# Kernel tuning notes

Measured on AMD Instinct MI355X. Metric: run time of the kernel, lower is better.

Reference implementation:

```python
"""Two layers of a hybrid diffusion / flow-matching backbone over latent tokens with a context prefix.

Each layer uses parallel head groups (Hymba-style). One combined input projection feeds three token mixers:
  A) multi-head latent attention (DeepSeek-V3 style) with low-rank q / kv and a decoupled 2-D axial rotary key,
  B) gated short convolution y = B * conv3(C * h),
  C) 2-D neighbourhood attention (8 x 16 clamped grid window plus a learned relative-position bias).
The head outputs are concatenated into one output projection. The channel mixer is a SwiGLU FFN. Each sub-layer
uses DeepNorm post-normalisation, x <- LN(alpha * x + gate * f(modulate(x))), with adaLN shift / scale / gate
computed from SiLU(c) for latent tokens and from SiLU(c_ctx) for context tokens.
Context tokens pass through the same weights but read only context tokens. Latent tokens read all context tokens
plus their latent keys, in one softmax.

Inputs:  x (BATCH, SEQ, D_MODEL), c (BATCH, D_MODEL), ctx (BATCH, CTX_LEN, D_MODEL), c_ctx (D_MODEL,),
         plus per-layer weights stacked on a leading DEPTH axis.
Output:  latent stream (BATCH, SEQ, D_MODEL).
"""
import jax, jax.numpy as jnp
from jax import lax

D_MODEL = 2048
BATCH = 4
SEQ = 2048
DEPTH = 2

CTX_LEN = 256
GRID_W = 64
MLA_HEADS = 6
MLA_Q_RANK = 512
MLA_KV_RANK = 512
MLA_NOPE = 128
MLA_ROPE = 64
MLA_V = 128
MLA_QK = MLA_NOPE + MLA_ROPE
MLA_OUT = MLA_HEADS * MLA_V
CONV_DIM = 512
CONV_WIDTH = 3
NA_HEADS = 6
NA_HEAD_DIM = 128
NA_DIM = NA_HEADS * NA_HEAD_DIM
NA_WIN_R = 8
NA_WIN_C = 16
MIX_DIM = MLA_OUT + CONV_DIM + NA_DIM
OFF_MLA_Q = 0
OFF_MLA_KV = OFF_MLA_Q + MLA_Q_RANK
OFF_CONV_B = OFF_MLA_KV + MLA_KV_RANK + MLA_ROPE
OFF_CONV_C = OFF_CONV_B + CONV_DIM
OFF_CONV_H = OFF_CONV_C + CONV_DIM
OFF_NA_Q = OFF_CONV_H + CONV_DIM
OFF_NA_K = OFF_NA_Q + NA_DIM
OFF_NA_V = OFF_NA_K + NA_DIM
IN_DIM = OFF_NA_V + NA_DIM
D_FF = -(-8 * D_MODEL // (3 * 256)) * 256
ROPE_THETA = 10000.0
LN_EPS = 1e-6
RMS_EPS = 1e-6
Q_BLOCK = 128
ADA_SCALE = 0.5
DEEPNORM_ALPHA = (2 * DEPTH) ** 0.25
DEEPNORM_BETA = (8 * DEPTH) ** -0.25


def layer_norm(x, g, b):
    xf = x.astype(jnp.float32)
    mu = jnp.mean(xf, axis=-1, keepdims=True)
    var = jnp.mean(jnp.square(xf - mu), axis=-1, keepdims=True)
    return ((xf - mu) * lax.rsqrt(var + LN_EPS) * g + b).astype(x.dtype)


def rms_norm(x, g):
    xf = x.astype(jnp.float32)
    return (xf * lax.rsqrt(jnp.mean(xf * xf, axis=-1, keepdims=True) + RMS_EPS) * g).astype(x.dtype)


def modulate(x, shift, scale):
    return x * (1 + scale) + shift


def heads(z, lo, n_heads, d):
    return z[..., lo:lo + n_heads * d].reshape(*z.shape[:-1], n_heads, d)


def axial_rope_tables(n_tokens, dtype):
    t = jnp.arange(n_tokens)
    row = (t // GRID_W).astype(jnp.float32)
    col = (t % GRID_W).astype(jnp.float32)
    n_freq = MLA_ROPE // 4
    inv = ROPE_THETA ** (-jnp.arange(n_freq, dtype=jnp.float32) / n_freq)
    ar = row[:, None] * inv
    ac = col[:, None] * inv
    ang = jnp.concatenate([ar, ar, ac, ac], axis=-1)
    return jnp.cos(ang).astype(dtype), jnp.sin(ang).astype(dtype)


def apply_axial_rope(x, cos, sin):
    a1, a2, b1, b2 = jnp.split(x, 4, axis=-1)
    rot = jnp.concatenate([-a2, a1, -b2, b1], axis=-1)
    return x * cos + rot * sin


def full_attention(q, k, v):
    scale = q.shape[-1] ** -0.5
    s = jnp.einsum('bqhd,bkhd->bhqk', q, k).astype(jnp.float32) * scale
    p = jax.nn.softmax(s, axis=-1).astype(v.dtype)
    return jnp.einsum('bhqk,bkhd->bqhd', p, v)


def blocked_attention(q, k, v):
    B, S, H, d = q.shape
    nb = S // Q_BLOCK
    qb = jnp.moveaxis(q.reshape(B, nb, Q_BLOCK, H, d), 1, 0)
    o = lax.map(lambda qi: full_attention(qi, k, v), qb)
    return jnp.moveaxis(o, 0, 1).reshape(B, S, H, v.shape[-1])


def mla_queries(z, g_q, w_qb):
    cq = rms_norm(z[..., OFF_MLA_Q:OFF_MLA_Q + MLA_Q_RANK], g_q)
    q = (cq @ w_qb).reshape(*z.shape[:-1], MLA_HEADS, MLA_QK)
    return q[..., :MLA_NOPE], q[..., MLA_NOPE:]


def mla_kv(z, g_kv, w_kvb):
    ckv = rms_norm(z[..., OFF_MLA_KV:OFF_MLA_KV + MLA_KV_RANK], g_kv)
    k_rope = z[..., OFF_MLA_KV + MLA_KV_RANK:OFF_CONV_B]
    kv = (ckv @ w_kvb).reshape(*z.shape[:-1], MLA_HEADS, MLA_NOPE + MLA_V)
    return kv[..., :MLA_NOPE], k_rope, kv[..., MLA_NOPE:]


def mla_keys(k_nope, k_rope):
    kr = jnp.broadcast_to(k_rope[..., None, :], k_nope.shape[:-1] + (MLA_ROPE,))
    return jnp.concatenate([k_nope, kr], axis=-1)


def gated_short_conv(z, w):
    gb = z[..., OFF_CONV_B:OFF_CONV_C]
    gc = z[..., OFF_CONV_C:OFF_CONV_H]
    h = z[..., OFF_CONV_H:OFF_NA_Q]
    u = jnp.pad(gc * h, ((0, 0), (1, 1), (0, 0)))
    y = u[:, :-2] * w[0] + u[:, 1:-1] * w[1] + u[:, 2:] * w[2]
    return gb * y


def neighbourhood_attention(q, k, v, k_ctx, v_ctx, rpb):
    B, S, H, d = q.shape
    rows = S // GRID_W
    kr = min(NA_WIN_R, rows)
    scale = d ** -0.5
    qg = q.reshape(B, rows, GRID_W, H, d)
    kg = k.reshape(B, rows, GRID_W, H, d)
    vg = v.reshape(B, rows, GRID_W, H, d)
    r = jnp.arange(rows)
    r0 = jnp.clip(r - kr // 2, 0, rows - kr)
    row_idx = r0[:, None] + jnp.arange(kr)[None, :]
    k_band = kg[:, row_idx]
    v_band = vg[:, row_idx]
    col = jnp.arange(GRID_W)
    c0 = jnp.clip(col - NA_WIN_C // 2, 0, GRID_W - NA_WIN_C)
    in_win = (col[None, :] >= c0[:, None]) & (col[None, :] < c0[:, None] + NA_WIN_C)
    dr = row_idx - r[:, None] + NA_WIN_R - 1
    dc = jnp.clip(col[None, :] - col[:, None], 1 - NA_WIN_C, NA_WIN_C - 1) + NA_WIN_C - 1
    bias = rpb[:, dr[:, None, :, None], dc[None, :, None, :]]
    s_loc = jnp.einsum('brqhd,brikhd->bhrqik', qg, k_band).astype(jnp.float32) * scale + bias.astype(jnp.float32)
    s_loc = jnp.where(in_win[:, None, :], s_loc, -jnp.inf)
    s_ctx = jnp.einsum('brqhd,bmhd->bhrqm', qg, k_ctx).astype(jnp.float32) * scale
    s = jnp.concatenate([s_loc.reshape(B, H, rows, GRID_W, kr * GRID_W), s_ctx], axis=-1)
    p = jax.nn.softmax(s, axis=-1).astype(v.dtype)
    p_loc = p[..., :kr * GRID_W].reshape(B, H, rows, GRID_W, kr, GRID_W)
    p_ctx = p[..., kr * GRID_W:]
    o = (jnp.einsum('bhrqik,brikhd->brqhd', p_loc, v_band)
         + jnp.einsum('bhrqm,bmhd->brqhd', p_ctx, v_ctx))
    return o.reshape(B, S, H, d)


def swiglu(x, w_gate, w_up, w_down):
    return (jax.nn.silu(x @ w_gate) * (x @ w_up)) @ w_down


def setup_inputs(seed: int = 0) -> dict:
    key = jax.random.key(seed)
    ks = jax.random.split(key, 24)
    L = DEPTH

    def nrm(k, shape, s):
        return jax.random.normal(k, shape, jnp.float32) * s

    return {
        'x': nrm(ks[0], (BATCH, SEQ, D_MODEL), 1.0),
        'c': nrm(ks[1], (BATCH, D_MODEL), 1.0),
        'ctx': nrm(ks[2], (BATCH, CTX_LEN, D_MODEL), 1.0),
        'c_ctx': nrm(ks[3], (D_MODEL,), 1.0),
        'ada_w': nrm(ks[4], (L, D_MODEL, 6 * D_MODEL), ADA_SCALE * D_MODEL ** -0.5),
        'ada_b': nrm(ks[5], (L, 6 * D_MODEL), 0.02),
        'w_in': nrm(ks[6], (L, D_MODEL, IN_DIM), D_MODEL ** -0.5),
        'mla_q_norm': 1.0 + nrm(ks[7], (L, MLA_Q_RANK), 0.02),
        'mla_wq_b': nrm(ks[8], (L, MLA_Q_RANK, MLA_HEADS * MLA_QK), MLA_Q_RANK ** -0.5),
        'mla_kv_norm': 1.0 + nrm(ks[9], (L, MLA_KV_RANK), 0.02),
        'mla_wkv_b': nrm(ks[10], (L, MLA_KV_RANK, MLA_HEADS * (MLA_NOPE + MLA_V)), MLA_KV_RANK ** -0.5),
        'conv_w': nrm(ks[11], (L, CONV_WIDTH, CONV_DIM), CONV_WIDTH ** -0.5),
        'na_rpb': nrm(ks[12], (L, NA_HEADS, 2 * NA_WIN_R - 1, 2 * NA_WIN_C - 1), 0.1),
        'w_out': nrm(ks[13], (L, MIX_DIM, D_MODEL), DEEPNORM_BETA * MIX_DIM ** -0.5),
        'ln1_g': 1.0 + nrm(ks[14], (L, D_MODEL), 0.02),
        'ln1_b': nrm(ks[15], (L, D_MODEL), 0.02),
        'ffn_w_gate': nrm(ks[16], (L, D_MODEL, D_FF), D_MODEL ** -0.5),
        'ffn_w_up': nrm(ks[17], (L, D_MODEL, D_FF), D_MODEL ** -0.5),
        'ffn_w_down': nrm(ks[18], (L, D_FF, D_MODEL), DEEPNORM_BETA * D_FF ** -0.5),
        'ln2_g': 1.0 + nrm(ks[19], (L, D_MODEL), 0.02),
        'ln2_b': nrm(ks[20], (L, D_MODEL), 0.02),
    }


def reference(x, c, ctx, c_ctx, ada_w, ada_b, w_in, mla_q_norm, mla_wq_b, mla_kv_norm, mla_wkv_b,
              conv_w, na_rpb, w_out, ln1_g, ln1_b, ffn_w_gate, ffn_w_up, ffn_w_down, ln2_g, ln2_b):
    B, S, _ = x.shape
    cos, sin = axial_rope_tables(S, x.dtype)
    h_ctx = ctx
    for l in range(DEPTH):
        last = l == DEPTH - 1
        sh1, sc1, g1, sh2, sc2, g2 = jnp.split(jax.nn.silu(c) @ ada_w[l] + ada_b[l], 6, axis=-1)
        csh1, csc1, cg1, csh2, csc2, cg2 = jnp.split(jax.nn.silu(c_ctx) @ ada_w[l] + ada_b[l], 6, axis=-1)

        z_lat = modulate(x, sh1[:, None], sc1[:, None]) @ w_in[l]
        z_ctx = modulate(h_ctx, csh1, csc1) @ w_in[l]

        qn, qr = mla_queries(z_lat, mla_q_norm[l], mla_wq_b[l])
        kn, kr, v = mla_kv(z_lat, mla_kv_norm[l], mla_wkv_b[l])
        q_lat = jnp.concatenate([qn, apply_axial_rope(qr, cos[:, None, :], sin[:, None, :])], axis=-1)
        k_lat = mla_keys(kn, apply_axial_rope(kr, cos, sin))
        ckn, ckr, cv = mla_kv(z_ctx, mla_kv_norm[l], mla_wkv_b[l])
        k_ctx = mla_keys(ckn, ckr)
        a_lat = blocked_attention(q_lat, jnp.concatenate([k_ctx, k_lat], axis=1),
                                  jnp.concatenate([cv, v], axis=1))

        conv_lat = gated_short_conv(z_lat, conv_w[l])

        nq = heads(z_lat, OFF_NA_Q, NA_HEADS, NA_HEAD_DIM)
        nk = heads(z_lat, OFF_NA_K, NA_HEADS, NA_HEAD_DIM)
        nv = heads(z_lat, OFF_NA_V, NA_HEADS, NA_HEAD_DIM)
        cnk = heads(z_ctx, OFF_NA_K, NA_HEADS, NA_HEAD_DIM)
        cnv = heads(z_ctx, OFF_NA_V, NA_HEADS, NA_HEAD_DIM)
        n_lat = neighbourhood_attention(nq, nk, nv, cnk, cnv, na_rpb[l])

        mix = jnp.concatenate([a_lat.reshape(B, S, MLA_OUT), conv_lat, n_lat.reshape(B, S, NA_DIM)], axis=-1)
        x_new = layer_norm(DEEPNORM_ALPHA * x + g1[:, None] * (mix @ w_out[l]), ln1_g[l], ln1_b[l])
        ffn = swiglu(modulate(x_new, sh2[:, None], sc2[:, None]), ffn_w_gate[l], ffn_w_up[l], ffn_w_down[l])
        x_new = layer_norm(DEEPNORM_ALPHA * x_new + g2[:, None] * ffn, ln2_g[l], ln2_b[l])

        if not last:
            cqn, cqr = mla_queries(z_ctx, mla_q_norm[l], mla_wq_b[l])
            a_ctx = full_attention(jnp.concatenate([cqn, cqr], axis=-1), k_ctx, cv)
            conv_ctx = gated_short_conv(z_ctx, conv_w[l])
            cnq = heads(z_ctx, OFF_NA_Q, NA_HEADS, NA_HEAD_DIM)
            n_ctx = full_attention(cnq, cnk, cnv)
            M = h_ctx.shape[1]
            mix_c = jnp.concatenate([a_ctx.reshape(B, M, MLA_OUT), conv_ctx, n_ctx.reshape(B, M, NA_DIM)], axis=-1)
            hc = layer_norm(DEEPNORM_ALPHA * h_ctx + cg1 * (mix_c @ w_out[l]), ln1_g[l], ln1_b[l])
            ffn_c = swiglu(modulate(hc, csh2, csc2), ffn_w_gate[l], ffn_w_up[l], ffn_w_down[l])
            h_ctx = layer_norm(DEEPNORM_ALPHA * hc + cg2 * ffn_c, ln2_g[l], ln2_b[l])
        x = x_new
    return x
```

## Files before the change

### kernel.hip

```cpp
#include <hip/hip_runtime.h>
#include <hip/hip_cooperative_groups.h>
#include <cstdio>
#include <cstdint>
namespace cg = cooperative_groups;

#define LAS __attribute__((address_space(3)))
typedef unsigned short bf16_t;
typedef short bf16x8 __attribute__((ext_vector_type(8)));
typedef short s16x4 __attribute__((ext_vector_type(4)));
typedef float f32x4 __attribute__((ext_vector_type(4)));
typedef float f32x16 __attribute__((ext_vector_type(16)));
typedef unsigned u32x4 __attribute__((ext_vector_type(4)));
typedef unsigned u32x2 __attribute__((ext_vector_type(2)));

constexpr int DM = 2048, NBATCH = 4, SEQ = 2048, CTXL = 256, NLAT = NBATCH * SEQ, NCTX = NBATCH * CTXL, MTOT = NLAT + NCTX;
constexpr int INDIM = 4928, ZLD = 5120, QLD = 3072, FF = 5632, MODLD = 6 * DM;
constexpr int ZC_Q = 0, ZC_KV = 512, ZC_CB = 1024, ZC_CC = 1536, ZC_CH = 2048, ZC_NQ = 2560, ZC_NK = 3328, ZC_NV = 4096, ZC_KR = 4864;
constexpr float LOG2E = 1.4426950408889634f;
constexpr float QS_MLA = 0.07216878364870323f * LOG2E;
constexpr float QS_NA = 0.08838834764831845f * LOG2E;
constexpr float DN_ALPHA = 1.4142135623730951f;
constexpr float LN_EPS = 1e-6f, RMS_EPS = 1e-6f;

constexpr size_t MiB = 1u << 20;
constexpr size_t WS_CTL = 0;
constexpr size_t WS_SSQ = 1 * MiB;
constexpr size_t WS_MOD = 2 * MiB;
constexpr size_t WS_W = 3 * MiB;
constexpr size_t W_IN = 0, W_QKV = 20 * MiB, W_O = 23 * MiB, W_GU = 31 * MiB, W_D = 75 * MiB, W_LAYER = 97 * MiB;
constexpr size_t WS_XM = WS_W + 2 * W_LAYER;
constexpr size_t WS_Z = WS_XM + 36 * MiB;
constexpr size_t WS_QKV = WS_Z + 90 * MiB;
constexpr size_t WS_H = WS_Z;
constexpr size_t WS_MIX = WS_QKV + 54 * MiB;
constexpr size_t WS_Y = WS_MIX + 36 * MiB;
constexpr size_t WS_XMID = WS_Y + 72 * MiB;
constexpr size_t WS_X1 = WS_XMID + 72 * MiB;
constexpr size_t WS_YS = WS_X1 + 72 * MiB;
constexpr size_t WS_END = WS_YS + 64 * MiB;
static_assert(WS_END <= 768 * MiB, "d_ws map");

constexpr int LDS_BYTES = 147456;
constexpr int JOB_OFF = 140 * 1024;

__device__ __forceinline__ unsigned cvt_pk_bf16(float lo, float hi) {
    typedef float f32x2_t __attribute__((ext_vector_type(2))); typedef __bf16 bf16x2_t __attribute__((ext_vector_type(2)));
    f32x2_t v = {lo, hi}; bf16x2_t b = __builtin_convertvector(v, bf16x2_t); return __builtin_bit_cast(unsigned, b);
}
__device__ __forceinline__ float bflo(unsigned w) { return __uint_as_float(w << 16); }
__device__ __forceinline__ float bfhi(unsigned w) { return __uint_as_float(w & 0xffff0000u); }
__device__ __forceinline__ u32x4 pack8(const f32x4 a, const f32x4 b) { u32x4 w; w.x = cvt_pk_bf16(a[0], a[1]); w.y = cvt_pk_bf16(a[2], a[3]); w.z = cvt_pk_bf16(b[0], b[1]); w.w = cvt_pk_bf16(b[2], b[3]); return w; }
__device__ __forceinline__ float wave_sum(float v) {
#pragma unroll
    for (int o = 1; o < 64; o <<= 1) v += __shfl_xor(v, o);
    return v;
}
#define LDS_WAIT() asm volatile("s_waitcnt lgkmcnt(0)" ::: "memory")

__device__ __forceinline__ void rope8(f32x4& v0, f32x4& v1, int fq, float pos) {
    const float sgn = (fq < 2) ? -1.f : 1.f;
    const int ib = 8 * (fq & 1);
#pragma unroll
    for (int e = 0; e < 4; ++e) {
        const float p0 = __shfl_xor(v0[e], 32), p1 = __shfl_xor(v1[e], 32);
        const float a0 = pos * __builtin_amdgcn_exp2f(-(float)(ib + e) * 0.8304820237218406f);
        const float a1 = pos * __builtin_amdgcn_exp2f(-(float)(ib + 4 + e) * 0.8304820237218406f);
        const float c0 = __cosf(a0), s0 = __sinf(a0), c1 = __cosf(a1), s1 = __sinf(a1);
        v0[e] = v0[e] * c0 + sgn * p0 * s0; v1[e] = v1[e] * c1 + sgn * p1 * s1;
    }
}

namespace pg8 {
constexpr int BM = 256, BK = 64, HALF = 128, HTB = HALF * BK * 2, STAGE_BYTES = 8 * HTB, NXCD = 8, WGM = 8;
__host__ __device__ __forceinline__ int lds_byte(int r, int c) { const int st = (r >> 4) * 2 + (c >> 5), rr = r & 15, cc = c & 31, ob = rr * 64 + cc * 2; return st * 1024 + (ob ^ (((ob >> 9) & 1) << 5)); }
__host__ __device__ __forceinline__ void stage_rc(int b, int& R, int& C) { const int st = b / 1024, sb = b % 1024, swz = sb ^ (((sb >> 9) & 1) << 5); R = (st >> 1) * 16 + swz / 64; C = (st & 1) * 32 + (swz % 64) / 2; }
__host__ __device__ __forceinline__ int perm32(int rho) { const int n = rho >> 4, i = rho & 15; return 8 * (i >> 2) + 4 * n + (i & 3); }
struct Unit { int pm, pn, kt0, nkt, ks; };
struct Gemm { const bf16_t* A; const bf16_t* Bt; int lda, ldb, K; int split_pn, split_off; };
struct StaticOrder {
    int nM, nN, nwg, G, c, nkt;
    __device__ void init(int nM_, int nN_, int G_, int c_, int nkt_) { nM = nM_; nN = nN_; nwg = nM * nN; G = G_; c = c_; nkt = nkt_; }
    __device__ bool map(long L, Unit& u) const {
        if (L >= nwg) return false; u.kt0 = 0; u.nkt = nkt; u.ks = 0;
        int wgid = (int)L; { const int q = nwg / NXCD, r = nwg % NXCD, xcd = wgid % NXCD, off = wgid / NXCD; wgid = (xcd < r ? xcd * (q + 1) : r * (q + 1) + (xcd - r) * q) + off; }
        const int nig = WGM * nN, gid = wgid / nig, fm = gid * WGM, gsz = (nM - fm) < WGM ? (nM - fm) : WGM;
        u.pm = fm + ((wgid % nig) % gsz); u.pn = (wgid % nig) / gsz; return true;
    }
    __device__ bool next(int i, Unit& u) const { return map((long)i * G + c, u); }
};
struct SplitOrder {
    StaticOrder lat; int nN, nk_even, nk_odd;
    __device__ void init(int nN_, int G_, int c_, int nkt_, int nk_even_, int nk_odd_) { lat.init(32, nN_, G_, c_, nkt_); nN = nN_; nk_even = nk_even_; nk_odd = nk_odd_; }
    __device__ bool next(int i, Unit& u) const {
        const long L = (long)i * lat.G + lat.c; const bool isl = L < lat.nwg;
        Unit a; (void)lat.map(isl ? L : 0, a);
        const int j = isl ? 0 : (int)(L - lat.nwg);
        const int sub = j & 7, cu = j >> 3;
        u.pn = isl ? a.pn : cu % nN; u.pm = isl ? a.pm : 32 + cu / nN; u.ks = isl ? 0 : sub;
        u.kt0 = isl ? 0 : (sub >> 1) * (nk_even + nk_odd) + (sub & 1) * nk_even; u.nkt = isl ? a.nkt : ((sub & 1) ? nk_odd : nk_even);
        return isl || j < 4 * nN * 8;
    }
};
template <class Epi, class Sched>
__device__ __forceinline__ void gemm_phase(LAS unsigned char* lds, const Gemm g, const Sched& S, const Epi& E, const int tid) {
    const int wid = __builtin_amdgcn_readfirstlane(tid >> 6), lane = tid & 63, wr = wid >> 2, wc = wid & 3, fr = lane & 15, fq = lane >> 4;
    unsigned voffA[2], voffB[2];
#pragma unroll
    for (int i = 0; i < 2; ++i) { int R, C; stage_rc(tid * 16 + i * 8192, R, C); const int Rb = (R & ~31) + perm32(R & 31);
        voffA[i] = (unsigned)(R * g.lda + C) * 2u; voffB[i] = (unsigned)(Rb * g.ldb + C) * 2u; }
    const size_t kstep = (size_t)(BK * 2);
    const size_t hstepA = (size_t)HALF * g.lda * 2, hstepB = (size_t)HALF * g.ldb * 2;
    const size_t tstepA = 2 * hstepA, tstepB = 2 * hstepB;
    const unsigned ldsw = (unsigned)wid * 1024u;
    const int aoff = lds_byte(wr * 64 + fr, fq * 8), boff = lds_byte(wc * 32 + fr, fq * 8);
#define PG8_SA(b, h) (((b) * 2 + (h)) * HTB)
#define PG8_SB(b, h) ((4 + (b) * 2 + (h)) * HTB)
#define PG8_STAGE(bufoff, gbase, voff) do { _Pragma("unroll") for (int _i = 0; _i < 2; ++_i) \
        __builtin_amdgcn_global_load_lds((const unsigned*)((const char*)(gbase) + (voff)[_i]), (LAS unsigned*)(lds + (bufoff) + ldsw + _i * 8192), 16, 0, 0); } while (0)
#define PG8_LDA(dst, b, h) do { _Pragma("unroll") for (int m = 0; m < 4; ++m) _Pragma("unroll") for (int k = 0; k < 2; ++k) dst[m][k] = *(const LAS bf16x8*)(lds + PG8_SA(b, h) + aoff + m * 2048 + k * 1024); } while (0)
#define PG8_LDB(dst, b, h) do { _Pragma("unroll") for (int n = 0; n < 2; ++n) _Pragma("unroll") for (int k = 0; k < 2; ++k) dst[n][k] = *(const LAS bf16x8*)(lds + PG8_SB(b, h) + boff + n * 2048 + k * 1024); } while (0)
#define PG8_MMA(ai, bj, At, Bt) do { __builtin_amdgcn_s_setprio(1); _Pragma("unroll") for (int m = 0; m < 4; ++m) _Pragma("unroll") for (int n = 0; n < 2; ++n) _Pragma("unroll") for (int k = 0; k < 2; ++k) \
        acc[ai][bj][m][n] = __builtin_amdgcn_mfma_f32_16x16x32_bf16(Bt[n][k], At[m][k], acc[ai][bj][m][n], 0, 0, 0); __builtin_amdgcn_s_setprio(0); } while (0)
#define PG8_WAIT_V(n) asm volatile("s_waitcnt vmcnt(" #n ")" ::: "memory")
#define PG8_WAIT_L(n) asm volatile("s_waitcnt lgkmcnt(" #n ")" ::: "memory")
#define PG8_BAR __builtin_amdgcn_s_barrier()
#define PG8_SCHED __builtin_amdgcn_sched_barrier(0)
    Unit cur, nxt; int ui = 0;
    if (!S.next(0, cur)) return;
    f32x4 acc[2][2][4][2];
#pragma unroll
    for (int a = 0; a < 2; ++a)
#pragma unroll
        for (int b = 0; b < 2; ++b)
#pragma unroll
            for (int m = 0; m < 4; ++m)
#pragma unroll
                for (int n = 0; n < 2; ++n) acc[a][b][m][n] = (f32x4){0.f, 0.f, 0.f, 0.f};
    bf16x8 At[4][2], B0[2][2], B1[2][2];
    const char* cA = (const char*)g.A + (size_t)cur.pm * tstepA + (cur.pn >= g.split_pn ? g.split_off : 0) + (size_t)cur.kt0 * kstep; const char* cB = (const char*)g.Bt + (size_t)cur.pn * tstepB + (size_t)cur.kt0 * kstep;
    PG8_STAGE(PG8_SB(0, 0), cB, voffB); PG8_STAGE(PG8_SB(0, 1), cB + hstepB, voffB); PG8_STAGE(PG8_SA(0, 0), cA, voffA); PG8_STAGE(PG8_SA(0, 1), cA + hstepA, voffA);
    if (wr == 1) PG8_BAR;
    PG8_WAIT_V(2); PG8_BAR;
    PG8_STAGE(PG8_SB(1, 0), cB + kstep, voffB); PG8_STAGE(PG8_SA(1, 0), cA + kstep, voffA); PG8_STAGE(PG8_SB(1, 1), cB + hstepB + kstep, voffB);
    PG8_WAIT_V(6); PG8_BAR;
    for (;;) {
        const bool has_next = S.next(ui + 1, nxt);
        const char* nA = has_next ? (const char*)g.A + (size_t)nxt.pm * tstepA + (nxt.pn >= g.split_pn ? g.split_off : 0) + (size_t)nxt.kt0 * kstep : cA; const char* nB = has_next ? (const char*)g.Bt + (size_t)nxt.pn * tstepB + (size_t)nxt.kt0 * kstep : cB;
        const int nt = cur.nkt;
        for (int t = 0; t < nt; t += 2) {
            const bool last = (t == nt - 2);
            const char* a1 = cA + (size_t)(t + 1) * kstep;
            const char* a2 = last ? nA : cA + (size_t)(t + 2) * kstep; const char* b2 = last ? nB : cB + (size_t)(t + 2) * kstep;
            const char* a3 = a2 + kstep; const char* b3 = b2 + kstep;
            PG8_LDB(B0, 0, 0); PG8_LDB(B1, 0, 1); PG8_SCHED; PG8_LDA(At, 0, 0); PG8_STAGE(PG8_SA(1, 1), a1 + hstepA, voffA);
            PG8_WAIT_V(8); PG8_WAIT_L(0); PG8_BAR; PG8_MMA(0, 0, At, B0); PG8_MMA(0, 1, At, B1); PG8_BAR; PG8_SCHED;
            PG8_LDA(At, 0, 1); PG8_STAGE(PG8_SB(0, 0), b2, voffB); PG8_STAGE(PG8_SB(0, 1), b2 + hstepB, voffB); PG8_STAGE(PG8_SA(0, 0), a2, voffA);
            PG8_WAIT_V(8); PG8_WAIT_L(0); PG8_BAR; PG8_MMA(1, 0, At, B0); PG8_MMA(1, 1, At, B1); PG8_BAR; PG8_SCHED;
            PG8_LDB(B0, 1, 0); PG8_LDB(B1, 1, 1); PG8_SCHED; PG8_LDA(At, 1, 0); PG8_STAGE(PG8_SA(0, 1), a2 + hstepA, voffA);
            PG8_WAIT_V(8); PG8_WAIT_L(0); PG8_BAR; PG8_MMA(0, 0, At, B0); PG8_MMA(0, 1, At, B1); PG8_BAR; PG8_SCHED;
            PG8_LDA(At, 1, 1); PG8_STAGE(PG8_SB(1, 0), b3, voffB); PG8_STAGE(PG8_SB(1, 1), b3 + hstepB, voffB); PG8_STAGE(PG8_SA(1, 0), a3, voffA);
            PG8_WAIT_V(8); PG8_WAIT_L(0); PG8_BAR; PG8_MMA(1, 0, At, B0); PG8_MMA(1, 1, At, B1); PG8_BAR; PG8_SCHED;
        }
        if (wr == 0) PG8_BAR;
        E(acc, cur, wr, wc, fr, fq);
        if (!has_next) break;
#pragma unroll
        for (int a = 0; a < 2; ++a)
#pragma unroll
            for (int b = 0; b < 2; ++b)
#pragma unroll
                for (int m = 0; m < 4; ++m)
#pragma unroll
                    for (int n = 0; n < 2; ++n) acc[a][b][m][n] = (f32x4){0.f, 0.f, 0.f, 0.f};
        cur = nxt; cA = nA; cB = nB; ++ui;
        if (wr == 1) PG8_BAR;
    }
    PG8_WAIT_V(0);
    PG8_BAR;
#undef PG8_SA
#undef PG8_SB
#undef PG8_STAGE
#undef PG8_LDA
#undef PG8_LDB
#undef PG8_MMA
#undef PG8_WAIT_V
#undef PG8_WAIT_L
#undef PG8_BAR
#undef PG8_SCHED
}
}
using pg8::Unit;
typedef f32x4 AccT[2][2][4][2];

struct EpiZ {
    bf16_t* Zp; float* ssq;
    __device__ __forceinline__ void operator()(const AccT& acc, const Unit& u, int wr, int wc, int fr, int fq) const {
        const int pn = u.pn, colb = pn * 256 + wc * 32 + 8 * fq;
#pragma unroll
        for (int ai = 0; ai < 2; ++ai)
#pragma unroll
            for (int m = 0; m < 4; ++m) {
                const int row = u.pm * 256 + ai * 128 + wr * 64 + m * 16 + fr;
                f32x4 a0 = acc[ai][0][m][0], a1 = acc[ai][0][m][1], b0 = acc[ai][1][m][0], b1 = acc[ai][1][m][1];
                if (pn < 4) {
                    f32x4 q = a0 * a0 + a1 * a1 + b0 * b0 + b1 * b1; float s = (q[0] + q[1]) + (q[2] + q[3]);
                    s += __shfl_xor(s, 16); s += __shfl_xor(s, 32);
                    if (fq == 0) atomicAdd(ssq + (size_t)row * 2 + (pn >> 1), s);
                } else if (pn >= 10 && pn < 13) { a0 *= QS_NA; a1 *= QS_NA; b0 *= QS_NA; b1 *= QS_NA; }
                else if (pn == 19 && wc < 2 && u.pm < 32) { const int t = row & (SEQ - 1); rope8(a0, a1, fq, (float)(wc == 0 ? (t >> 6) : (t & 63))); }
                bf16_t* p = Zp + (size_t)row * ZLD + colb;
                *(u32x4*)p = pack8(a0, a1); *(u32x4*)(p + 128) = pack8(b0, b1);
            }
    }
};
struct EpiQKV {
    bf16_t* O; const float* ssq;
    __device__ __forceinline__ void operator()(const AccT& acc, const Unit& u, int wr, int wc, int fr, int fq) const {
        const int pn = u.pn, colb = pn * 256 + wc * 32 + 8 * fq; const bool isq = pn < 6;
#pragma unroll
        for (int ai = 0; ai < 2; ++ai)
#pragma unroll
            for (int m = 0; m < 4; ++m) {
                const int row = u.pm * 256 + ai * 128 + wr * 64 + m * 16 + fr;
                float rs = __builtin_amdgcn_rsqf(ssq[(size_t)row * 2 + (isq ? 0 : 1)] * (1.0f / 512.0f) + RMS_EPS); if (isq) rs *= QS_MLA;
                f32x4 a0 = acc[ai][0][m][0] * rs, a1 = acc[ai][0][m][1] * rs, b0 = acc[ai][1][m][0] * rs, b1 = acc[ai][1][m][1] * rs;
                bf16_t* p = O + (size_t)row * QLD + colb;
                *(u32x4*)p = pack8(a0, a1);
                if (isq) {
                    if (wc < 2) { if (u.pm < 32) { const int t = row & (SEQ - 1); rope8(b0, b1, fq, (float)(wc == 0 ? (t >> 6) : (t & 63))); } *(u32x4*)(p + 128) = pack8(b0, b1); }
                } else *(u32x4*)(p + 128) = pack8(b0, b1);
            }
    }
};
struct EpiRes {
    const float* xlat; const float* xctx; const float* gate; float* Yp; float* YS;
    __device__ __forceinline__ void operator()(const AccT& acc, const Unit& u, int wr, int wc, int fr, int fq) const {
        const int bidx = u.pm < 32 ? (u.pm >> 3) : 4; const float* xr = u.pm < 32 ? xlat : xctx;
        const int colb = u.pn * 256 + wc * 32 + 8 * fq;
        const float* gp = gate + (size_t)bidx * MODLD + colb;
        const f32x4 g00 = *(const f32x4*)gp, g01 = *(const f32x4*)(gp + 4), g10 = *(const f32x4*)(gp + 128), g11 = *(const f32x4*)(gp + 132);
#pragma unroll
        for (int ai = 0; ai < 2; ++ai)
#pragma unroll
            for (int m = 0; m < 4; ++m) {
                const int row = u.pm * 256 + ai * 128 + wr * 64 + m * 16 + fr;
                const float* xp = xr + (size_t)row * DM + colb; float* yp = (u.pm < 32 || YS == nullptr) ? Yp + (size_t)row * DM + colb : YS + ((size_t)u.ks * NCTX + (row - NLAT)) * DM + colb;
                f32x4 x00 = {0.f, 0.f, 0.f, 0.f}, x01 = x00, x10 = x00, x11 = x00;
                if (u.kt0 == 0) { x00 = *(const f32x4*)xp; x01 = *(const f32x4*)(xp + 4); x10 = *(const f32x4*)(xp + 128); x11 = *(const f32x4*)(xp + 132); }
                *(f32x4*)yp = x00 * DN_ALPHA + g00 * acc[ai][0][m][0]; *(f32x4*)(yp + 4) = x01 * DN_ALPHA + g01 * acc[ai][0][m][1];
                *(f32x4*)(yp + 128) = x10 * DN_ALPHA + g10 * acc[ai][1][m][0]; *(f32x4*)(yp + 132) = x11 * DN_ALPHA + g11 * acc[ai][1][m][1];
            }
    }
};
struct EpiSwiGLU {
    bf16_t* H;
    __device__ __forceinline__ void operator()(const AccT& acc, const Unit& u, int wr, int wc, int fr, int fq) const {
        const int colb = u.pn * 128 + wc * 32 + 8 * fq;
#pragma unroll
        for (int ai = 0; ai < 2; ++ai)
#pragma unroll
            for (int m = 0; m < 4; ++m) {
                const int row = u.pm * 256 + ai * 128 + wr * 64 + m * 16 + fr;
                f32x4 h0, h1;
#pragma unroll
                for (int e = 0; e < 4; ++e) {
                    const float g0 = acc[ai][0][m][0][e], g1 = acc[ai][0][m][1][e];
                    h0[e] = g0 * __builtin_amdgcn_rcpf(1.0f + __builtin_amdgcn_exp2f(-g0 * LOG2E)) * acc[ai][1][m][0][e];
                    h1[e] = g1 * __builtin_amdgcn_rcpf(1.0f + __builtin_amdgcn_exp2f(-g1 * LOG2E)) * acc[ai][1][m][1][e];
                }
                *(u32x4*)(H + (size_t)row * FF + colb) = pack8(h0, h1);
            }
    }
};

struct AttnJob {
    const bf16_t* Q; const bf16_t* Kn; const bf16_t* Kr; const bf16_t* V; bf16_t* O;
    int ldq, ldk, ldkr, ldv, ldo;
    int q0, ctx_base, nctx_tiles, lat_base, nlat_tiles;
    int R0, krow_lo; const float* rpb;
};
__device__ __forceinline__ int crow(int i, int hi) { return (i & 3) + 8 * (i >> 2) + 4 * hi; }
__device__ __forceinline__ s16x4 vtr(const LAS unsigned char* p) { return __builtin_bit_cast(s16x4, __builtin_amdgcn_ds_read_tr16_b64_v4i16((LAS s16x4*)p)); }

template <int DQK, bool NA>
__device__ __forceinline__ void attn_unit(LAS unsigned char* lds, const AttnJob& J, const int tid) {
    constexpr int KSTR = DQK * 2 + 16, VSTR = 320, KBUF = 64 * KSTR, VBUF = 64 * VSTR, NS = DQK / 16, KCH = DQK / 8, NKC = (64 * KCH) / 512;
    constexpr int BIAS_OFF = 2 * KBUF + 2 * VBUF;
    const int lane = tid & 63, l32 = lane & 31, hi = lane >> 5;
    const int wid = __builtin_amdgcn_readfirstlane(tid >> 6);
    bf16x8 qf[NS];
    { const bf16_t* qp = J.Q + (size_t)(J.q0 + wid * 32 + l32) * J.ldq + 8 * hi;
#pragma unroll
      for (int s = 0; s < NS; ++s) qf[s] = *(const bf16x8*)(qp + 16 * s); }
    LAS float* biasL = (LAS float*)(lds + BIAS_OFF);
    if (NA) { for (int i = tid; i < 15 * 31; i += 512) biasL[i] = J.rpb[i] * LOG2E; }
    const int qc = 32 * (wid & 1) + l32, c0 = min(max(qc - 8, 0), 48), qr = J.R0 + (wid >> 1), r0 = min(max(qr - 4, 0), 24);
    f32x16 O[4];
#pragma unroll
    for (int d = 0; d < 4; ++d)
#pragma unroll
        for (int i = 0; i < 16; ++i) O[d][i] = 0.f;
    float mrun = -1e30f, lsum = 0.f;
    const int nt = J.nctx_tiles + J.nlat_tiles;
    u32x4 kreg[NKC], vreg[2];
#define ATT_LOAD(t) do { const int tb_ = (t) < J.nctx_tiles ? J.ctx_base + 64 * (t) : J.lat_base + 64 * ((t) - J.nctx_tiles); \
        _Pragma("unroll") for (int i_ = 0; i_ < NKC; ++i_) { const int c_ = tid + 512 * i_, key_ = c_ / KCH, cc_ = c_ % KCH; \
            const bf16_t* src_ = (DQK == 128 || cc_ < 16) ? J.Kn + (size_t)(tb_ + key_) * J.ldk + cc_ * 8 : J.Kr + (size_t)(tb_ + key_) * J.ldkr + (cc_ - 16) * 8; kreg[i_] = *(const u32x4*)src_; } \
        _Pragma("unroll") for (int i_ = 0; i_ < 2; ++i_) { const int c_ = tid + 512 * i_, key_ = c_ >> 4, cc_ = c_ & 15; vreg[i_] = *(const u32x4*)(J.V + (size_t)(tb_ + key_) * J.ldv + cc_ * 8); } } while (0)
#define ATT_STORE(buf) do { \
        _Pragma("unroll") for (int i_ = 0; i_ < NKC; ++i_) { const int c_ = tid + 512 * i_, key_ = c_ / KCH, cc_ = c_ % KCH; *(LAS u32x4*)(lds + (buf) * KBUF + key_ * KSTR + cc_ * 16) = kreg[i_]; } \
        _Pragma("unroll") for (int i_ = 0; i_ < 2; ++i_) { const int c_ = tid + 512 * i_, key_ = c_ >> 4, cc_ = c_ & 15; *(LAS u32x4*)(lds + 2 * KBUF + (buf) * VBUF + key_ * VSTR + cc_ * 16) = vreg[i_]; } } while (0)
    ATT_LOAD(0);
    for (int t = 0; t < nt; ++t) {
        const int buf = t & 1;
        ATT_STORE(buf);
        if (t + 1 < nt) ATT_LOAD(t + 1);
        __syncthreads();
        bool active = true; int dr = 0;
        if (NA && t >= J.nctx_tiles) { const int kr = J.krow_lo + (t - J.nctx_tiles); active = (kr >= r0) && (kr < r0 + 8); dr = kr - qr + 7; }
        if (active) {
            const LAS unsigned char* Kb = lds + buf * KBUF + l32 * KSTR + 16 * hi;
            const LAS unsigned char* Vb = lds + 2 * KBUF + buf * VBUF + (4 * hi + ((lane & 15) >> 2)) * VSTR + ((lane >> 4) & 1) * 32 + (lane & 3) * 8;
            f32x16 S[2];
#pragma unroll
            for (int kb = 0; kb < 2; ++kb) {
#pragma unroll
                for (int i = 0; i < 16; ++i) S[kb][i] = 0.f;
#pragma unroll
                for (int s = 0; s < NS; ++s) { const bf16x8 kf = *(const LAS bf16x8*)(Kb + kb * 32 * KSTR + 32 * s); S[kb] = __builtin_amdgcn_mfma_f32_32x32x16_bf16(kf, qf[s], S[kb], 0, 0, 0); }
            }
            if (NA && t >= J.nctx_tiles) {
                int wb = 4 * hi - c0; asm volatile("" : "+v"(wb));
                const LAS float* brow = biasL + dr * 31 + 15 - qc + 4 * hi;
#pragma unroll
                for (int kb = 0; kb < 2; ++kb)
#pragma unroll
                    for (int i = 0; i < 16; ++i) { const int kcc = 32 * kb + (i & 3) + 8 * (i >> 2); const bool inw = (unsigned)(kcc + wb) < 16u;
                        const float bv = brow[kcc]; S[kb][i] = inw ? S[kb][i] + bv : -1e30f; }
            }
            float mx = S[0][0];
#pragma unroll
            for (int i = 1; i < 16; ++i) mx = fmaxf(mx, S[0][i]);
#pragma unroll
            for (int i = 0; i < 16; ++i) mx = fmaxf(mx, S[1][i]);
            mx = fmaxf(mx, __shfl_xor(mx, 32));
            const float mnew = fmaxf(mrun, mx), alpha = __builtin_amdgcn_exp2f(mrun - mnew); mrun = mnew;
            float ps = 0.f;
#pragma unroll
            for (int kb = 0; kb < 2; ++kb)
#pragma unroll
                for (int i = 0; i < 16; ++i) { S[kb][i] = __builtin_amdgcn_exp2f(S[kb][i] - mnew); ps += S[kb][i]; }
            lsum = lsum * alpha + ps;
#pragma unroll
            for (int d = 0; d < 4; ++d)
#pragma unroll
                for (int i = 0; i < 16; ++i) O[d][i] *= alpha;
#pragma unroll
            for (int kb = 0; kb < 2; ++kb)
#pragma unroll
                for (int s = 0; s < 2; ++s) {
                    u32x4 pw; pw.x = cvt_pk_bf16(S[kb][8 * s], S[kb][8 * s + 1]); pw.y = cvt_pk_bf16(S[kb][8 * s + 2], S[kb][8 * s + 3]); pw.z = cvt_pk_bf16(S[kb][8 * s + 4], S[kb][8 * s + 5]); pw.w = cvt_pk_bf16(S[kb][8 * s + 6], S[kb][8 * s + 7]);
                    const bf16x8 pf = __builtin_bit_cast(bf16x8, pw);
#pragma unroll
                    for (int d = 0; d < 4; ++d) {
                        const LAS unsigned char* vp = Vb + (32 * kb + 16 * s) * VSTR + d * 64;
                        const s16x4 lo = vtr(vp), hh = vtr(vp + 8 * VSTR);
                        const bf16x8 vf = __builtin_shufflevector(lo, hh, 0, 1, 2, 3, 4, 5, 6, 7);
                        O[d] = __builtin_amdgcn_mfma_f32_32x32x16_bf16(vf, pf, O[d], 0, 0, 0);
                    }
                }
        }
    }
#undef ATT_LOAD
#undef ATT_STORE
    lsum += __shfl_xor(lsum, 32);
    const float inv = 1.0f / lsum;
    bf16_t* op = J.O + (size_t)(J.q0 + wid * 32 + l32) * J.ldo + 4 * hi;
#pragma unroll
    for (int d = 0; d < 4; ++d)
#pragma unroll
        for (int j = 0; j < 4; ++j) { u32x2 w; w.x = cvt_pk_bf16(O[d][4 * j] * inv, O[d][4 * j + 1] * inv); w.y = cvt_pk_bf16(O[d][4 * j + 2] * inv, O[d][4 * j + 3] * inv);
            *(u32x2*)(op + 32 * d + 8 * j) = w; }
}


#define XB_TMO      128
#define XB_XCNT(j)  (256  + 64 * (j))
#define XB_XSUB(j)  (1280 + 64 * (j))
#define XB_XGEN(j)  (2304 + 64 * (j))
#define XB_TOP      3328
#define XB_TOPGEN   3392
#define XCD_BAR_WORDS 3456
#define XB_SPIN_CAP (1u << 20)
__device__ __forceinline__ unsigned xb_ld(unsigned* p)              { return __hip_atomic_load(p, __ATOMIC_RELAXED, __HIP_MEMORY_SCOPE_AGENT); }
__device__ __forceinline__ unsigned xb_add(unsigned* p, unsigned v) { return __hip_atomic_fetch_add(p, v, __ATOMIC_RELAXED, __HIP_MEMORY_SCOPE_AGENT); }
__device__ __forceinline__ unsigned xb_xcc_id() { return (unsigned)__builtin_amdgcn_s_getreg((3 << 11) | 20) & 0xFu; }
#define XB_SPIN(cond, bar) do { unsigned _sp = 0; while (cond) { __builtin_amdgcn_s_sleep(1); \
    if ((++_sp & 255u) == 0u) { if (xb_ld(&(bar)[XB_TMO])) break; if (_sp > XB_SPIN_CAP) { atomicAdd(&(bar)[XB_TMO], 1u); break; } } } } while (0)
struct XcdBarrier { unsigned* bar; unsigned x; volatile LAS unsigned* st; };
__device__ __forceinline__ XcdBarrier xcd_barrier_post(unsigned* bar, volatile LAS unsigned* st) {
    XcdBarrier b; b.bar = bar; b.x = xb_xcc_id(); b.st = st;
    if (threadIdx.x == 0) (void)xb_add(&bar[XB_XCNT(b.x)], 1u);
    return b;
}
__device__ __forceinline__ void xcd_barrier_complete(unsigned* bar, unsigned x, unsigned& nloc, unsigned& nx) {
    const unsigned G = gridDim.x * gridDim.y * gridDim.z;
    unsigned sum, cnt, mine, sp = 0u;
    for (;;) {
        sum = 0u; cnt = 0u; mine = 0u;
#pragma unroll
        for (unsigned j = 0; j < 16; ++j) { const unsigned c = xb_ld(&bar[XB_XCNT(j)]); sum += c; cnt += (c > 0u) ? 1u : 0u; mine = (j == x) ? c : mine; }
        if (sum == G) break;
        __builtin_amdgcn_s_sleep(1);
        if ((++sp & 255u) == 0u) { if (xb_ld(&bar[XB_TMO])) break; if (sp > XB_SPIN_CAP) { atomicAdd(&bar[XB_TMO], 1u); break; } }
    }
    nloc = mine > 0u ? mine : 1u; nx = cnt > 0u ? cnt : 1u;
}
__device__ __forceinline__ void xcd_barrier(const XcdBarrier& b) {
    asm volatile("s_waitcnt vmcnt(0)" ::: "memory");
    __syncthreads();
    if (threadIdx.x == 0) {
        unsigned* bar = b.bar;
        __builtin_amdgcn_s_waitcnt(0);
        unsigned nloc = b.st[0], nx = b.st[1];
        if (nloc == 0u) { xcd_barrier_complete(bar, b.x, nloc, nx); b.st[0] = nloc; b.st[1] = nx; }
        const unsigned old = xb_add(&bar[XB_XSUB(b.x)], 1u);
        const unsigned gen = old / nloc;
        if (old + 1u == (gen + 1u) * nloc) {
            __builtin_amdgcn_fence(__ATOMIC_RELEASE, "agent");
            asm volatile("s_waitcnt vmcnt(0)" ::: "memory");
            const unsigned og = xb_add(&bar[XB_TOP], 1u);
            const unsigned tg = og / nx;
            if (og + 1u == (tg + 1u) * nx) xb_add(&bar[XB_TOPGEN], 1u);
            else XB_SPIN(xb_ld(&bar[XB_TOPGEN]) == tg, bar);
            __builtin_amdgcn_fence(__ATOMIC_ACQUIRE, "agent");
            xb_add(&bar[XB_XGEN(b.x)], 1u);
            asm volatile("s_waitcnt vmcnt(0)" ::: "memory");
        } else {
            XB_SPIN(xb_ld(&bar[XB_XGEN(b.x)]) == gen, bar);
            __builtin_amdgcn_fence(__ATOMIC_ACQUIRE, "agent");
            asm volatile("s_waitcnt vmcnt(0)" ::: "memory");
        }
    }
    __syncthreads();
}

struct Args {
    const float* in[21]; float* out; unsigned char* ws; int ph_lo, ph_hi;
};
constexpr int NPHASE = 18;
#ifndef MK_EN
#define MK_EN 0xFFFF
#endif
#define EN(k) (((MK_EN) >> (k)) & 1)

__device__ __forceinline__ void transpose_item(const float* W, int N, int K, bf16_t* WT, int dst_row0, int k0, int n0, const float* kscale, LAS float* scr, int lane) {
#pragma unroll 8
    for (int i = 0; i < 32; ++i) { const int kk = 2 * i + (lane >> 5); float v = W[(size_t)(k0 + kk) * N + n0 + (lane & 31)]; if (kscale) v *= kscale[k0 + kk]; scr[kk * 33 + (lane & 31)] = v; }
    LDS_WAIT();
    const int c = lane & 7;
#pragma unroll
    for (int j = 0; j < 4; ++j) { const int n = (lane >> 3) + 8 * j; const LAS float* s = scr + (8 * c) * 33 + n;
        u32x4 o; o.x = cvt_pk_bf16(s[0 * 33], s[1 * 33]); o.y = cvt_pk_bf16(s[2 * 33], s[3 * 33]); o.z = cvt_pk_bf16(s[4 * 33], s[5 * 33]); o.w = cvt_pk_bf16(s[6 * 33], s[7 * 33]);
        *(u32x4*)(WT + (size_t)(dst_row0 + n) * K + k0 + 8 * c) = o; }
    LDS_WAIT();
}

template <bool DO_LN>
__device__ __forceinline__ void row_pass(const float* yrow, const float* lg, const float* lb, float* xout, bf16_t* xm, const float* sh, const float* sc, int lane, int nslab = 1) {
    f32x4 v[8];
#pragma unroll
    for (int j = 0; j < 8; ++j) v[j] = *(const f32x4*)(yrow + 4 * lane + 256 * j);
    for (int sl = 1; sl < nslab; ++sl) {
#pragma unroll
        for (int j = 0; j < 8; ++j) v[j] += *(const f32x4*)(yrow + (size_t)sl * NCTX * DM + 4 * lane + 256 * j);
    }
    if (DO_LN) {
        float s = 0.f;
#pragma unroll
        for (int j = 0; j < 8; ++j) s += (v[j][0] + v[j][1]) + (v[j][2] + v[j][3]);
        const float mean = wave_sum(s) * (1.0f / DM); float q = 0.f;
#pragma unroll
        for (int j = 0; j < 8; ++j) { v[j] = v[j] - mean; q += (v[j][0] * v[j][0] + v[j][1] * v[j][1]) + (v[j][2] * v[j][2] + v[j][3] * v[j][3]); }
        const float rstd = 1.0f / sqrtf(wave_sum(q) * (1.0f / DM) + LN_EPS);
#pragma unroll
        for (int j = 0; j < 8; ++j) { const f32x4 g = *(const f32x4*)(lg + 4 * lane + 256 * j), b = *(const f32x4*)(lb + 4 * lane + 256 * j); v[j] = v[j] * rstd * g + b; }
        if (xout) {
#pragma unroll
            for (int j = 0; j < 8; ++j) *(f32x4*)(xout + 4 * lane + 256 * j) = v[j];
        }
    }
    if (xm) {
#pragma unroll
        for (int j = 0; j < 8; ++j) { const f32x4 a = *(const f32x4*)(sc + 4 * lane + 256 * j), b = *(const f32x4*)(sh + 4 * lane + 256 * j); const f32x4 o = v[j] * (a + 1.0f) + b;
            u32x2 w; w.x = cvt_pk_bf16(o[0], o[1]); w.y = cvt_pk_bf16(o[2], o[3]); *(u32x2*)(xm + 4 * lane + 256 * j) = w; }
    }
}

typedef const __attribute__((address_space(4))) Args* KArgP;
__device__ __forceinline__ void run_phase(const int ph, LAS unsigned char* lds, const KArgP ap0, const int G, const int bx) {
        int tid = threadIdx.x; asm volatile("" : "+v"(tid));
        const int lane = tid & 63, wave = __builtin_amdgcn_readfirstlane(tid >> 6);
        KArgP ap = ap0; asm volatile("" : "+s"(ap));
        unsigned char* ws = ap->ws;
#define x_in (ap->in[0])
#define c_in (ap->in[1])
#define ctx_in (ap->in[2])
#define cctx_in (ap->in[3])
#define ada_w (ap->in[4])
#define ada_b (ap->in[5])
#define w_in (ap->in[6])
#define q_norm (ap->in[7])
#define wq_b (ap->in[8])
#define kv_norm (ap->in[9])
#define wkv_b (ap->in[10])
#define conv_w (ap->in[11])
#define na_rpb (ap->in[12])
#define w_out (ap->in[13])
#define ln1_g (ap->in[14])
#define ln1_b (ap->in[15])
#define w_gate (ap->in[16])
#define w_up (ap->in[17])
#define w_down (ap->in[18])
#define ln2_g (ap->in[19])
#define ln2_b (ap->in[20])
#define ctl ((unsigned*)(ws + WS_CTL))
#define SSQ ((float*)(ws + WS_SSQ))
#define MOD ((float*)(ws + WS_MOD))
#define XM ((bf16_t*)(ws + WS_XM))
#define Z ((bf16_t*)(ws + WS_Z))
#define QKV ((bf16_t*)(ws + WS_QKV))
#define HB ((bf16_t*)(ws + WS_H))
#define MIX ((bf16_t*)(ws + WS_MIX))
#define Y ((float*)(ws + WS_Y))
#define XMID ((float*)(ws + WS_XMID))
#define X1 ((float*)(ws + WS_X1))
#define YSLAB ((float*)(ws + WS_YS))
        if (ph == 0) { if (EN(0)) {
            for (int i = bx * 512 + tid; i < 8192; i += G * 512) ctl[i] = 0u;
            for (int i = bx * 512 + tid; i < 2 * MTOT * 2; i += G * 512) SSQ[i] = 0.f;
            {
                LAS float* sL = (LAS float*)lds; LAS float* red = (LAS float*)(lds + 40960);
                if (bx < 192) {
                    for (int i = tid; i < 5 * DM; i += 512) { const int b = i >> 11, k = i & (DM - 1); const float v = (b < 4) ? c_in[b * DM + k] : cctx_in[k]; sL[i] = v / (1.0f + __expf(-v)); }
                    __syncthreads();
                    for (int job = bx; job < 192; job += G) {
                        const int l = job / 96, col0 = (job % 96) * 128, c4 = tid & 31, ks = tid >> 5;
                        const float* Wp = ada_w + ((size_t)l * DM + ks * 128) * MODLD + col0 + c4 * 4;
                        f32x4 a0 = {0.f, 0.f, 0.f, 0.f}, a1 = a0, a2 = a0, a3 = a0, a4 = a0;
#pragma unroll 8
                        for (int k = 0; k < 128; ++k) { const f32x4 w = *(const f32x4*)(Wp + (size_t)k * MODLD); const int kk = ks * 128 + k;
                            a0 += w * sL[kk]; a1 += w * sL[DM + kk]; a2 += w * sL[2 * DM + kk]; a3 += w * sL[3 * DM + kk]; a4 += w * sL[4 * DM + kk]; }
                        *(LAS f32x4*)(red + (ks * 5 + 0) * 128 + c4 * 4) = a0; *(LAS f32x4*)(red + (ks * 5 + 1) * 128 + c4 * 4) = a1; *(LAS f32x4*)(red + (ks * 5 + 2) * 128 + c4 * 4) = a2;
                        *(LAS f32x4*)(red + (ks * 5 + 3) * 128 + c4 * 4) = a3; *(LAS f32x4*)(red + (ks * 5 + 4) * 128 + c4 * 4) = a4;
                        __syncthreads();
                        for (int i = tid; i < 640; i += 512) { const int b = i >> 7, cc = i & 127; float s = ada_b[(size_t)l * MODLD + col0 + cc];
#pragma unroll
                            for (int k2 = 0; k2 < 16; ++k2) s += red[(k2 * 5 + b) * 128 + cc];
                            MOD[((size_t)l * 5 + b) * MODLD + col0 + cc] = s; }
                        __syncthreads();
                    }
                }
                __syncthreads();
            }
            {
                LAS float* scr = (LAS float*)(lds + wave * 16384);
                const int gw = bx * 8 + wave, NGW = G * 8;
                constexpr int I_IN = 32 * 154, I_Q = 8 * 36, I_KV = 8 * 48, I_O = 32 * 64, I_G = 32 * 176, I_D = 88 * 64, I_LAYER = I_IN + I_Q + I_KV + I_O + 2 * I_G + I_D;
                for (int it = gw; it < 2 * I_LAYER; it += NGW) {
                    const int l = it / I_LAYER; int r = it % I_LAYER;
                    unsigned char* wl = ws + WS_W + (size_t)l * W_LAYER;
                    if (r < I_IN) { const int kb = r / 154, n0 = (r % 154) * 32; const int d0 = n0 < 1024 ? n0 : (n0 < 1088 ? n0 + 3840 : n0 - 64);
                        transpose_item(w_in + (size_t)l * DM * INDIM, INDIM, DM, (bf16_t*)(wl + W_IN), d0, kb * 64, n0, nullptr, scr, lane); continue; } r -= I_IN;
                    if (r < I_Q) { const int kb = r / 36, n0 = (r % 36) * 32; const int d0 = (n0 / 192) * 256 + (n0 % 192);
                        transpose_item(wq_b + (size_t)l * 512 * 1152, 1152, 512, (bf16_t*)(wl + W_QKV), d0, kb * 64, n0, q_norm + l * 512, scr, lane); continue; } r -= I_Q;
                    if (r < I_KV) { const int kb = r / 48, n0 = (r % 48) * 32;
                        transpose_item(wkv_b + (size_t)l * 512 * 1536, 1536, 512, (bf16_t*)(wl + W_QKV), 1536 + n0, kb * 64, n0, kv_norm + l * 512, scr, lane); continue; } r -= I_KV;
                    if (r < I_O) { const int kb = r / 64, n0 = (r % 64) * 32;
                        transpose_item(w_out + (size_t)l * DM * DM, DM, DM, (bf16_t*)(wl + W_O), n0, kb * 64, n0, nullptr, scr, lane); continue; } r -= I_O;
                    if (r < I_G) { const int kb = r / 176, n0 = (r % 176) * 32; const int d0 = (n0 / 128) * 256 + (n0 % 128);
                        transpose_item(w_gate + (size_t)l * DM * FF, FF, DM, (bf16_t*)(wl + W_GU), d0, kb * 64, n0, nullptr, scr, lane); continue; } r -= I_G;
                    if (r < I_G) { const int kb = r / 176, n0 = (r % 176) * 32; const int d0 = (n0 / 128) * 256 + 128 + (n0 % 128);
                        transpose_item(w_up + (size_t)l * DM * FF, FF, DM, (bf16_t*)(wl + W_GU), d0, kb * 64, n0, nullptr, scr, lane); continue; } r -= I_G;
                    { const int kb = r / 64, n0 = (r % 64) * 32;
                        transpose_item(w_down + (size_t)l * FF * DM, DM, FF, (bf16_t*)(wl + W_D), n0, kb * 64, n0, nullptr, scr, lane); }
                }
                const u32x4 z4 = {0u, 0u, 0u, 0u};
                for (int i = bx * 512 + tid; i < 2 * (192 * 256 + 384 * 64); i += G * 512) {
                    const int l = i / (192 * 256 + 384 * 64); int r = i % (192 * 256 + 384 * 64); unsigned char* wl = ws + WS_W + (size_t)l * W_LAYER;
                    if (r < 192 * 256) { *(u32x4*)((bf16_t*)(wl + W_IN) + (size_t)(4928 + r / 256) * DM + (r % 256) * 8) = z4; }
                    else { r -= 192 * 256; const int rr = r / 64, h = rr / 64, j = rr % 64; *(u32x4*)((bf16_t*)(wl + W_QKV) + (size_t)(h * 256 + 192 + j) * 512 + (r % 64) * 8) = z4; }
                }
            }
        } } else if (ph == 1) { if (EN(1))
            for (int row = bx * 8 + wave; row < MTOT; row += G * 8) {
                const int bidx = row < NLAT ? (row >> 11) : 4; const float* src = row < NLAT ? x_in + (size_t)row * DM : ctx_in + (size_t)(row - NLAT) * DM;
                const float* mod = MOD + (size_t)bidx * MODLD;
                row_pass<false>(src, nullptr, nullptr, nullptr, XM + (size_t)row * DM, mod, mod + DM, lane);
            }
        } else {
            const int l = (ph - 2) >> 3, sub = (ph - 2) & 7; const bool last = (l == 1);
            unsigned char* wl = ws + WS_W + (size_t)l * W_LAYER;
            float* ssq = SSQ + (size_t)l * MTOT * 2;
            const float* modl = MOD + (size_t)l * 5 * MODLD;
            const int nMpost = last ? 32 : 36;
            if (sub == 0) { if (EN(2)) {
                pg8::Gemm g{XM, (const bf16_t*)(wl + W_IN), DM, DM, DM, 1 << 30, 0}; pg8::StaticOrder S; S.init(36, 20, G, bx, DM / 64);
                EpiZ E{Z, ssq}; pg8::gemm_phase(lds, g, S, E, tid);
            } } else if (sub == 1) { if (EN(3)) {
                pg8::Gemm g{Z + ZC_Q, (const bf16_t*)(wl + W_QKV), ZLD, 512, 512, 6, 512 * 2}; pg8::StaticOrder S; S.init(36, 12, G, bx, 512 / 64);
                EpiQKV E{QKV, ssq}; pg8::gemm_phase(lds, g, S, E, tid);
            } } else if (sub == 2) { if (EN(4)) {
                unsigned* ctr = ctl + 64 * (1 + l);
                const int nctxq = last ? 0 : 24, nconv = last ? 128 : 144;
                const int J_NA = 192, J_MC = 384, J_NC = J_MC + nctxq, J_CV = J_NC + nctxq, J_END = J_CV + nconv;
                LAS int* jobslot = (LAS int*)(lds + JOB_OFF);
                for (;;) {
                    __syncthreads();
                    if (tid == 0) *jobslot = (int)atomicAdd(ctr, 1u);
                    __syncthreads();
                    const int job = __builtin_amdgcn_readfirstlane(*jobslot);
                    if (job >= J_END) break;
                    int tj = tid; asm volatile("" : "+v"(tj));
                    AttnJob J; J.R0 = 0; J.krow_lo = 0; J.rpb = nullptr; J.ldo = DM;
                    if (job < J_NA) {
                        const int b = job / 48, h = (job / 8) % 6, qb = job % 8;
                        J.Q = QKV + h * 256; J.ldq = QLD; J.Kn = QKV + 1536 + h * 256; J.ldk = QLD; J.Kr = Z + ZC_KR; J.ldkr = ZLD; J.V = QKV + 1536 + h * 256 + 128; J.ldv = QLD;
                        J.O = MIX + h * 128; J.q0 = b * SEQ + qb * 256; J.ctx_base = NLAT + b * CTXL; J.nctx_tiles = 4; J.lat_base = b * SEQ; J.nlat_tiles = 32;
                        if (EN(10)) attn_unit<192, false>(lds, J, tj);
                    } else if (job < J_MC) {
                        const int j = job - J_NA, b = j / 48, h = (j / 8) % 6, rb = j % 8, R0 = 4 * rb;
                        const int klo = min(max(R0 - 4, 0), 24), khi = min(max(R0 - 1, 0), 24) + 7;
                        J.Q = Z + ZC_NQ + h * 128; J.ldq = ZLD; J.Kn = Z + ZC_NK + h * 128; J.ldk = ZLD; J.Kr = nullptr; J.ldkr = 0; J.V = Z + ZC_NV + h * 128; J.ldv = ZLD;
                        J.O = MIX + 1280 + h * 128; J.q0 = b * SEQ + 256 * rb; J.ctx_base = NLAT + b * CTXL; J.nctx_tiles = 4; J.lat_base = b * SEQ + 64 * klo; J.nlat_tiles = khi - klo + 1;
                        J.R0 = R0; J.krow_lo = klo; J.rpb = na_rpb + ((size_t)l * 6 + h) * 15 * 31;
                        if (EN(11)) attn_unit<128, true>(lds, J, tj);
                    } else if (job < J_NC) {
                        const int j = job - J_MC, b = j / 6, h = j % 6;
                        J.Q = QKV + h * 256; J.ldq = QLD; J.Kn = QKV + 1536 + h * 256; J.ldk = QLD; J.Kr = Z + ZC_KR; J.ldkr = ZLD; J.V = QKV + 1536 + h * 256 + 128; J.ldv = QLD;
                        J.O = MIX + h * 128; J.q0 = NLAT + b * CTXL; J.ctx_base = NLAT + b * CTXL; J.nctx_tiles = 4; J.lat_base = 0; J.nlat_tiles = 0;
                        if (EN(10)) attn_unit<192, false>(lds, J, tj);
                    } else if (job < J_CV) {
                        const int j = job - J_NC, b = j / 6, h = j % 6;
                        J.Q = Z + ZC_NQ + h * 128; J.ldq = ZLD; J.Kn = Z + ZC_NK + h * 128; J.ldk = ZLD; J.Kr = nullptr; J.ldkr = 0; J.V = Z + ZC_NV + h * 128; J.ldv = ZLD;
                        J.O = MIX + 1280 + h * 128; J.q0 = NLAT + b * CTXL; J.ctx_base = NLAT + b * CTXL; J.nctx_tiles = 4; J.lat_base = 0; J.nlat_tiles = 0;
                        if (EN(12)) attn_unit<128, false>(lds, J, tj);
                    } else {
                        const int cj = job - J_CV; const float* cw = conv_w + (size_t)l * 3 * 512;
                        for (int it = tj; it < 64 * 64; it += 512) {
                            const int row = cj * 64 + (it >> 6), ch = (it & 63) * 8;
                            const int pos = row < NLAT ? (row & (SEQ - 1)) : ((row - NLAT) & (CTXL - 1)), len = row < NLAT ? SEQ : CTXL;
                            const bf16_t* zr = Z + (size_t)row * ZLD;
                            const u32x4 zz = {0u, 0u, 0u, 0u};
                            const u32x4 gb = *(const u32x4*)(zr + ZC_CB + ch);
                            const u32x4 c1 = *(const u32x4*)(zr + ZC_CC + ch), h1 = *(const u32x4*)(zr + ZC_CH + ch);
                            const u32x4 c0v = pos > 0 ? *(const u32x4*)(zr - ZLD + ZC_CC + ch) : zz, h0v = pos > 0 ? *(const u32x4*)(zr - ZLD + ZC_CH + ch) : zz;
                            const u32x4 c2 = pos < len - 1 ? *(const u32x4*)(zr + ZLD + ZC_CC + ch) : zz, h2 = pos < len - 1 ? *(const u32x4*)(zr + ZLD + ZC_CH + ch) : zz;
                            const f32x4 w0a = *(const f32x4*)(cw + ch), w0b = *(const f32x4*)(cw + ch + 4), w1a = *(const f32x4*)(cw + 512 + ch), w1b = *(const f32x4*)(cw + 512 + ch + 4);
                            const f32x4 w2a = *(const f32x4*)(cw + 1024 + ch), w2b = *(const f32x4*)(cw + 1024 + ch + 4);
                            u32x4 o;
#pragma unroll
                            for (int e = 0; e < 4; ++e) {
                                const float wl0 = e < 2 ? w0a[2 * e] : w0b[2 * e - 4], wh0 = e < 2 ? w0a[2 * e + 1] : w0b[2 * e - 3];
                                const float wl1 = e < 2 ? w1a[2 * e] : w1b[2 * e - 4], wh1 = e < 2 ? w1a[2 * e + 1] : w1b[2 * e - 3];
                                const float wl2 = e < 2 ? w2a[2 * e] : w2b[2 * e - 4], wh2 = e < 2 ? w2a[2 * e + 1] : w2b[2 * e - 3];
                                const float ylo = bflo(c0v[e]) * bflo(h0v[e]) * wl0 + bflo(c1[e]) * bflo(h1[e]) * wl1 + bflo(c2[e]) * bflo(h2[e]) * wl2;
                                const float yhi = bfhi(c0v[e]) * bfhi(h0v[e]) * wh0 + bfhi(c1[e]) * bfhi(h1[e]) * wh1 + bfhi(c2[e]) * bfhi(h2[e]) * wh2;
                                o[e] = cvt_pk_bf16(bflo(gb[e]) * ylo, bfhi(gb[e]) * yhi);
                            }
                            *(u32x4*)(MIX + (size_t)row * DM + 768 + ch) = o;
                        }
                    }
                }
            } } else if (sub == 3) { if (EN(5)) {
                pg8::Gemm g{MIX, (const bf16_t*)(wl + W_O), DM, DM, DM, 1 << 30, 0};
                if (!last) { pg8::SplitOrder S; S.init(8, G, bx, DM / 64, 4, 4); EpiRes E{x_in, ctx_in - (size_t)NLAT * DM, modl + 2 * DM, Y, YSLAB}; pg8::gemm_phase(lds, g, S, E, tid); }
                else { pg8::StaticOrder S; S.init(32, 8, G, bx, DM / 64); EpiRes E{X1, X1, modl + 2 * DM, Y, nullptr}; pg8::gemm_phase(lds, g, S, E, tid); }
            } } else if (sub == 4) { if (EN(6)) {
                for (int row = bx * 8 + wave; row < nMpost * 256; row += G * 8) {
                    const int bidx = row < NLAT ? (row >> 11) : 4; const float* mod = modl + (size_t)bidx * MODLD;
                    const bool slab = row >= NLAT;
                    row_pass<true>(slab ? YSLAB + (size_t)(row - NLAT) * DM : Y + (size_t)row * DM, ln1_g + l * DM, ln1_b + l * DM, XMID + (size_t)row * DM, XM + (size_t)row * DM, mod + 3 * DM, mod + 4 * DM, lane, slab ? 8 : 1);
                }
            } } else if (sub == 5) { if (EN(7)) {
                pg8::Gemm g{XM, (const bf16_t*)(wl + W_GU), DM, DM, DM, 1 << 30, 0}; pg8::StaticOrder S; S.init(nMpost, 44, G, bx, DM / 64);
                EpiSwiGLU E{HB}; pg8::gemm_phase(lds, g, S, E, tid);
            } } else if (sub == 6) { if (EN(8)) {
                pg8::Gemm g{HB, (const bf16_t*)(wl + W_D), FF, FF, FF, 1 << 30, 0}; EpiRes E{XMID, XMID, modl + 5 * DM, Y, last ? nullptr : YSLAB};
                if (!last) { pg8::SplitOrder S; S.init(8, G, bx, FF / 64, 12, 10); pg8::gemm_phase(lds, g, S, E, tid); }
                else { pg8::StaticOrder S; S.init(32, 8, G, bx, FF / 64); pg8::gemm_phase(lds, g, S, E, tid); }
            } } else { if (EN(9)) {
                for (int row = bx * 8 + wave; row < nMpost * 256; row += G * 8) {
                    const int bidx = row < NLAT ? (row >> 11) : 4;
                    if (!last) { const float* mod = MOD + (size_t)(5 + bidx) * MODLD; const bool slab = row >= NLAT;
                        row_pass<true>(slab ? YSLAB + (size_t)(row - NLAT) * DM : Y + (size_t)row * DM, ln2_g + l * DM, ln2_b + l * DM, X1 + (size_t)row * DM, XM + (size_t)row * DM, mod, mod + DM, lane, slab ? 8 : 1); }
                    else row_pass<true>(Y + (size_t)row * DM, ln2_g + l * DM, ln2_b + l * DM, ap->out + (size_t)row * DM, nullptr, nullptr, nullptr, lane);
                }
            } }
        }
}
__global__ void __launch_bounds__(512, 2) mega_fwd(Args args) {
    extern __shared__ __attribute__((aligned(16))) unsigned char lds_raw[];
    LAS unsigned char* lds = (LAS unsigned char*)lds_raw;
    cg::grid_group grid = cg::this_grid();
    const int G = gridDim.x, bx = blockIdx.x;
    const KArgP ap0 = (KArgP)__builtin_amdgcn_kernarg_segment_ptr();
    const int lo = ap0->ph_lo, hi_ph = ap0->ph_hi;
    volatile LAS unsigned* bst = (volatile LAS unsigned*)(lds + JOB_OFF + 64);
    if (threadIdx.x == 0) { bst[0] = 0u; bst[1] = 0u; }
    __syncthreads();
    XcdBarrier xb; xb.bar = (unsigned*)(ap0->ws + WS_CTL) + 4096; xb.x = 0; xb.st = bst;
#define RUN(k) if (lo <= (k) && (k) < hi_ph) { run_phase((k), lds, ap0, G, bx); if ((k) + 1 < hi_ph) { if ((k) == lo) { grid.sync(); xb = xcd_barrier_post(xb.bar, bst); } else xcd_barrier(xb); } }
    RUN(0) RUN(1) RUN(2) RUN(3) RUN(4) RUN(5) RUN(6) RUN(7) RUN(8) RUN(9) RUN(10) RUN(11) RUN(12) RUN(13) RUN(14) RUN(15) RUN(16) RUN(17)
#undef RUN
}

#ifndef MK_PER_PHASE
#define MK_PER_PHASE 0
#endif
extern "C" void kernel_launch(void* const* d_in, const int* in_sizes, int n_in, void* d_out, int out_size, void* d_ws, size_t ws_size, hipStream_t stream) {
    static int grid = 0;
    if (grid == 0) {
        if (n_in != 21 || ws_size < WS_END) { fprintf(stderr, "kernel_launch: expected 21 inputs and >= %zu bytes of workspace; got %d, %zu\n", (size_t)WS_END, n_in, ws_size); grid = -1; return; }
        int dev = 0, cus = 0, per_cu = 0;
        (void)hipGetDevice(&dev); (void)hipDeviceGetAttribute(&cus, hipDeviceAttributeMultiprocessorCount, dev);
        if (hipFuncSetAttribute((const void*)mega_fwd, hipFuncAttributeMaxDynamicSharedMemorySize, LDS_BYTES) != hipSuccess) { fprintf(stderr, "kernel_launch: hipFuncSetAttribute failed\n"); grid = -1; return; }
        if (hipOccupancyMaxActiveBlocksPerMultiprocessor(&per_cu, (const void*)mega_fwd, 512, LDS_BYTES) != hipSuccess || per_cu < 1) { fprintf(stderr, "kernel_launch: occupancy query says %d blocks per CU\n", per_cu); per_cu = 1; }
        (void)hipGetLastError();
        grid = cus;
        if (grid > cus * per_cu) grid = cus * per_cu;
    }
    if (grid < 0) return;
    Args a{};
    for (int i = 0; i < 21; ++i) a.in[i] = (const float*)d_in[i];
    a.out = (float*)d_out; a.ws = (unsigned char*)d_ws;
#if MK_PER_PHASE
    for (int ph = 0; ph < NPHASE; ++ph) { a.ph_lo = ph; a.ph_hi = ph + 1; void* kargs[] = {&a};
        hipError_t e = hipLaunchCooperativeKernel((const void*)mega_fwd, dim3(grid), dim3(512), kargs, LDS_BYTES, stream);
        if (e != hipSuccess) { fprintf(stderr, "launch %d failed: %s\n", ph, hipGetErrorString(e)); break; } }
#else
    a.ph_lo = 0; a.ph_hi = NPHASE; void* kargs[] = {&a};
    hipError_t e = hipLaunchCooperativeKernel((const void*)mega_fwd, dim3(grid), dim3(512), kargs, LDS_BYTES, stream);
    if (e != hipSuccess) fprintf(stderr, "cooperative launch failed: %s (grid %d)\n", hipGetErrorString(e), grid);
#endif
}
```

Before: 2.300 ms.

## Repack attention K/V per head, XCD-local job queues, pipeline attention MFMA fragment loads

The GEMM epilogues now scatter MLA and neighbourhood-attention K/V into contiguous per-(batch,head) buffers with context keys first, and the rope key is replicated per head. This lets attention tiles load with simple coalesced patterns instead of strided reads from the wide Z/QKV rows. Attention jobs are split across eight per-XCD atomic counters with work stealing, so blocks on one XCD tend to share K/V in their local L2. The attention inner loop also double-buffers K and V fragment reads from LDS around sched barriers, skips output rescaling when no lane's max changed, and uses a lighter barrier. A probe-mask hook is added to re-run phases, but it is off by default. The cost is extra workspace, duplicated rope-key writes, and more scattered epilogue stores.

After: 2.299 ms. Within noise of the previous version (-0.1%).

```diff
diff --git a/kernel.hip b/kernel.hip
--- a/kernel.hip
+++ b/kernel.hip
@@ -37,7 +37,11 @@
 constexpr size_t WS_XMID = WS_Y + 72 * MiB;
 constexpr size_t WS_X1 = WS_XMID + 72 * MiB;
 constexpr size_t WS_YS = WS_X1 + 72 * MiB;
-constexpr size_t WS_END = WS_YS + 64 * MiB;
+constexpr size_t WS_KM = WS_YS + 64 * MiB;
+constexpr size_t WS_VM = WS_KM + 21 * MiB;
+constexpr size_t WS_NKM = WS_VM + 14 * MiB;
+constexpr size_t WS_NVM = WS_NKM + 14 * MiB;
+constexpr size_t WS_END = WS_NVM + 14 * MiB;
 static_assert(WS_END <= 768 * MiB, "d_ws map");
 
 constexpr int LDS_BYTES = 147456;
@@ -192,8 +196,10 @@
 using pg8::Unit;
 typedef f32x4 AccT[2][2][4][2];
 
+constexpr int NKEY = CTXL + SEQ;
+__device__ __forceinline__ int key_slot(int row) { return row < NLAT ? (row >> 11) * 6 * NKEY + CTXL + (row & (SEQ - 1)) : ((row - NLAT) >> 8) * 6 * NKEY + ((row - NLAT) & (CTXL - 1)); }
 struct EpiZ {
-    bf16_t* Zp; float* ssq;
+    bf16_t* Zp; float* ssq; bf16_t* KM; bf16_t* NKM; bf16_t* NVM;
     __device__ __forceinline__ void operator()(const AccT& acc, const Unit& u, int wr, int wc, int fr, int fq) const {
         const int pn = u.pn, colb = pn * 256 + wc * 32 + 8 * fq;
 #pragma unroll
@@ -208,13 +214,22 @@
                     if (fq == 0) atomicAdd(ssq + (size_t)row * 2 + (pn >> 1), s);
                 } else if (pn >= 10 && pn < 13) { a0 *= QS_NA; a1 *= QS_NA; b0 *= QS_NA; b1 *= QS_NA; }
                 else if (pn == 19 && wc < 2 && u.pm < 32) { const int t = row & (SEQ - 1); rope8(a0, a1, fq, (float)(wc == 0 ? (t >> 6) : (t & 63))); }
-                bf16_t* p = Zp + (size_t)row * ZLD + colb;
-                *(u32x4*)p = pack8(a0, a1); *(u32x4*)(p + 128) = pack8(b0, b1);
+                if (pn >= 13 && pn < 19) {
+                    bf16_t* dst = (pn < 16 ? NKM : NVM) + ((size_t)key_slot(row) + (size_t)(2 * ((pn - 13) % 3)) * NKEY) * 128 + wc * 32 + 8 * fq;
+                    *(u32x4*)dst = pack8(a0, a1); *(u32x4*)(dst + (size_t)NKEY * 128) = pack8(b0, b1);
+                } else if (pn == 19) {
+                    if (wc < 2) { bf16_t* dst = KM + (size_t)key_slot(row) * 192 + 128 + wc * 32 + 8 * fq; const u32x4 w = pack8(a0, a1);
+#pragma unroll
+                        for (int h = 0; h < 6; ++h) *(u32x4*)(dst + (size_t)h * NKEY * 192) = w; }
+                } else {
+                    bf16_t* p = Zp + (size_t)row * ZLD + colb;
+                    *(u32x4*)p = pack8(a0, a1); *(u32x4*)(p + 128) = pack8(b0, b1);
+                }
             }
     }
 };
 struct EpiQKV {
-    bf16_t* O; const float* ssq;
+    bf16_t* O; const float* ssq; bf16_t* KM; bf16_t* VM;
     __device__ __forceinline__ void operator()(const AccT& acc, const Unit& u, int wr, int wc, int fr, int fq) const {
         const int pn = u.pn, colb = pn * 256 + wc * 32 + 8 * fq; const bool isq = pn < 6;
 #pragma unroll
@@ -225,10 +240,13 @@
                 float rs = __builtin_amdgcn_rsqf(ssq[(size_t)row * 2 + (isq ? 0 : 1)] * (1.0f / 512.0f) + RMS_EPS); if (isq) rs *= QS_MLA;
                 f32x4 a0 = acc[ai][0][m][0] * rs, a1 = acc[ai][0][m][1] * rs, b0 = acc[ai][1][m][0] * rs, b1 = acc[ai][1][m][1] * rs;
                 bf16_t* p = O + (size_t)row * QLD + colb;
-                *(u32x4*)p = pack8(a0, a1);
                 if (isq) {
+                    *(u32x4*)p = pack8(a0, a1);
                     if (wc < 2) { if (u.pm < 32) { const int t = row & (SEQ - 1); rope8(b0, b1, fq, (float)(wc == 0 ? (t >> 6) : (t & 63))); } *(u32x4*)(p + 128) = pack8(b0, b1); }
-                } else *(u32x4*)(p + 128) = pack8(b0, b1);
+                } else {
+                    const size_t ks = (size_t)key_slot(row) + (size_t)(pn - 6) * NKEY;
+                    *(u32x4*)(KM + ks * 192 + wc * 32 + 8 * fq) = pack8(a0, a1); *(u32x4*)(VM + ks * 128 + wc * 32 + 8 * fq) = pack8(b0, b1);
+                }
             }
     }
 };
@@ -284,7 +302,7 @@
 
 template <int DQK, bool NA>
 __device__ __forceinline__ void attn_unit(LAS unsigned char* lds, const AttnJob& J, const int tid) {
-    constexpr int KSTR = DQK * 2 + 16, VSTR = 320, KBUF = 64 * KSTR, VBUF = 64 * VSTR, NS = DQK / 16, KCH = DQK / 8, NKC = (64 * KCH) / 512;
+    constexpr int KSTR = DQK * 2 + 16, VSTR = 320, KBUF = 64 * KSTR, VBUF = 64 * VSTR, NS = DQK / 16, NKC = DQK / 64, NG = 2 * NS / 4;
     constexpr int BIAS_OFF = 2 * KBUF + 2 * VBUF;
     const int lane = tid & 63, l32 = lane & 31, hi = lane >> 5;
     const int wid = __builtin_amdgcn_readfirstlane(tid >> 6);
@@ -292,8 +310,8 @@
     { const bf16_t* qp = J.Q + (size_t)(J.q0 + wid * 32 + l32) * J.ldq + 8 * hi;
 #pragma unroll
       for (int s = 0; s < NS; ++s) qf[s] = *(const bf16x8*)(qp + 16 * s); }
-    LAS float* biasL = (LAS float*)(lds + BIAS_OFF);
-    if (NA) { for (int i = tid; i < 15 * 31; i += 512) biasL[i] = J.rpb[i] * LOG2E; }
+    LAS float* biasL = (LAS float*)(lds + BIAS_OFF) + 64;
+    if (NA) { for (int i = tid; i < 64 + 15 * 31 + 128; i += 512) { const int j = i - 64; biasL[j] = (j >= 0 && j < 15 * 31) ? J.rpb[j] * LOG2E : 0.f; } }
     const int qc = 32 * (wid & 1) + l32, c0 = min(max(qc - 8, 0), 48), qr = J.R0 + (wid >> 1), r0 = min(max(qr - 4, 0), 24);
     f32x16 O[4];
 #pragma unroll
@@ -303,19 +321,25 @@
     float mrun = -1e30f, lsum = 0.f;
     const int nt = J.nctx_tiles + J.nlat_tiles;
     u32x4 kreg[NKC], vreg[2];
-#define ATT_LOAD(t) do { const int tb_ = (t) < J.nctx_tiles ? J.ctx_base + 64 * (t) : J.lat_base + 64 * ((t) - J.nctx_tiles); \
-        _Pragma("unroll") for (int i_ = 0; i_ < NKC; ++i_) { const int c_ = tid + 512 * i_, key_ = c_ / KCH, cc_ = c_ % KCH; \
-            const bf16_t* src_ = (DQK == 128 || cc_ < 16) ? J.Kn + (size_t)(tb_ + key_) * J.ldk + cc_ * 8 : J.Kr + (size_t)(tb_ + key_) * J.ldkr + (cc_ - 16) * 8; kreg[i_] = *(const u32x4*)src_; } \
-        _Pragma("unroll") for (int i_ = 0; i_ < 2; ++i_) { const int c_ = tid + 512 * i_, key_ = c_ >> 4, cc_ = c_ & 15; vreg[i_] = *(const u32x4*)(J.V + (size_t)(tb_ + key_) * J.ldv + cc_ * 8); } } while (0)
-#define ATT_STORE(buf) do { \
-        _Pragma("unroll") for (int i_ = 0; i_ < NKC; ++i_) { const int c_ = tid + 512 * i_, key_ = c_ / KCH, cc_ = c_ % KCH; *(LAS u32x4*)(lds + (buf) * KBUF + key_ * KSTR + cc_ * 16) = kreg[i_]; } \
-        _Pragma("unroll") for (int i_ = 0; i_ < 2; ++i_) { const int c_ = tid + 512 * i_, key_ = c_ >> 4, cc_ = c_ & 15; *(LAS u32x4*)(lds + 2 * KBUF + (buf) * VBUF + key_ * VSTR + cc_ * 16) = vreg[i_]; } } while (0)
+#define ATT_TB(t) ((t) < J.nctx_tiles ? J.ctx_base + 64 * (t) : J.lat_base + 64 * ((t) - J.nctx_tiles))
+#define ATT_LOAD(t) do { const int tb_ = ATT_TB(t); const bf16_t* kp_ = J.Kn + (size_t)(tb_ + (tid >> 3)) * J.ldk + (tid & 7) * 8; \
+        kreg[0] = *(const u32x4*)kp_; kreg[1] = *(const u32x4*)(kp_ + 64); \
+        if (DQK == 192) kreg[NKC - 1] = *(const u32x4*)(J.Kr + (size_t)(tb_ + (tid >> 3)) * J.ldkr + (tid & 7) * 8); \
+        const bf16_t* vp_ = J.V + (size_t)(tb_ + (tid >> 3)) * J.ldv + (tid & 7) * 8; vreg[0] = *(const u32x4*)vp_; vreg[1] = *(const u32x4*)(vp_ + 64); } while (0)
+#define ATT_STORE(buf) do { LAS unsigned char* kd_ = lds + (buf) * KBUF + (tid >> 3) * KSTR + (tid & 7) * 16; \
+        _Pragma("unroll") for (int i_ = 0; i_ < NKC; ++i_) *(LAS u32x4*)(kd_ + 128 * i_) = kreg[i_]; \
+        LAS unsigned char* vd_ = lds + 2 * KBUF + (buf) * VBUF + (tid >> 3) * VSTR + (tid & 7) * 16; *(LAS u32x4*)vd_ = vreg[0]; *(LAS u32x4*)(vd_ + 128) = vreg[1]; } while (0)
+#define ATT_BAR() do { asm volatile("s_waitcnt lgkmcnt(0)" ::: "memory"); __builtin_amdgcn_s_barrier(); asm volatile("" ::: "memory"); } while (0)
+#define ATT_KF(dst, g) do { _Pragma("unroll") for (int j_ = 0; j_ < 4; ++j_) { const int idx_ = 4 * (g) + j_; dst[j_] = *(const LAS bf16x8*)(Kb + (idx_ / NS) * 32 * KSTR + 32 * (idx_ % NS)); } } while (0)
+#define ATT_VF(dst, g) do { _Pragma("unroll") for (int d_ = 0; d_ < 4; ++d_) { const LAS unsigned char* vp_ = Vb + (16 * (g)) * VSTR + d_ * 64; \
+        const s16x4 lo_ = vtr(vp_), hh_ = vtr(vp_ + 8 * VSTR); dst[d_] = __builtin_shufflevector(lo_, hh_, 0, 1, 2, 3, 4, 5, 6, 7); } } while (0)
     ATT_LOAD(0);
+#pragma unroll 1
     for (int t = 0; t < nt; ++t) {
         const int buf = t & 1;
         ATT_STORE(buf);
         if (t + 1 < nt) ATT_LOAD(t + 1);
-        __syncthreads();
+        ATT_BAR();
         bool active = true; int dr = 0;
         if (NA && t >= J.nctx_tiles) { const int kr = J.krow_lo + (t - J.nctx_tiles); active = (kr >= r0) && (kr < r0 + 8); dr = kr - qr + 7; }
         if (active) {
@@ -323,12 +347,20 @@
             const LAS unsigned char* Vb = lds + 2 * KBUF + buf * VBUF + (4 * hi + ((lane & 15) >> 2)) * VSTR + ((lane >> 4) & 1) * 32 + (lane & 3) * 8;
             f32x16 S[2];
 #pragma unroll
-            for (int kb = 0; kb < 2; ++kb) {
+            for (int kb = 0; kb < 2; ++kb)
 #pragma unroll
                 for (int i = 0; i < 16; ++i) S[kb][i] = 0.f;
-#pragma unroll
-                for (int s = 0; s < NS; ++s) { const bf16x8 kf = *(const LAS bf16x8*)(Kb + kb * 32 * KSTR + 32 * s); S[kb] = __builtin_amdgcn_mfma_f32_32x32x16_bf16(kf, qf[s], S[kb], 0, 0, 0); }
-            }
+            bf16x8 fa[4], fb[4];
+            ATT_KF(fa, 0);
+#pragma unroll
+            for (int g = 0; g < NG; ++g) {
+                if (g + 1 < NG) { if (g & 1) ATT_KF(fa, g + 1); else ATT_KF(fb, g + 1); }
+                __builtin_amdgcn_sched_barrier(0);
+#pragma unroll
+                for (int j = 0; j < 4; ++j) { const int idx = 4 * g + j; S[idx / NS] = __builtin_amdgcn_mfma_f32_32x32x16_bf16((g & 1) ? fb[j] : fa[j], qf[idx % NS], S[idx / NS], 0, 0, 0); }
+                __builtin_amdgcn_sched_barrier(0);
+            }
+            ATT_VF(fa, 0);
             if (NA && t >= J.nctx_tiles) {
                 int wb = 4 * hi - c0; asm volatile("" : "+v"(wb));
                 const LAS float* brow = biasL + dr * 31 + 15 - qc + 4 * hi;
@@ -336,7 +368,7 @@
                 for (int kb = 0; kb < 2; ++kb)
 #pragma unroll
                     for (int i = 0; i < 16; ++i) { const int kcc = 32 * kb + (i & 3) + 8 * (i >> 2); const bool inw = (unsigned)(kcc + wb) < 16u;
-                        const float bv = brow[kcc]; S[kb][i] = inw ? S[kb][i] + bv : -1e30f; }
+                        S[kb][i] = (S[kb][i] + brow[kcc]) + (inw ? 0.f : -1e30f); }
             }
             float mx = S[0][0];
 #pragma unroll
@@ -351,28 +383,31 @@
 #pragma unroll
                 for (int i = 0; i < 16; ++i) { S[kb][i] = __builtin_amdgcn_exp2f(S[kb][i] - mnew); ps += S[kb][i]; }
             lsum = lsum * alpha + ps;
-#pragma unroll
-            for (int d = 0; d < 4; ++d)
-#pragma unroll
-                for (int i = 0; i < 16; ++i) O[d][i] *= alpha;
-#pragma unroll
-            for (int kb = 0; kb < 2; ++kb)
-#pragma unroll
-                for (int s = 0; s < 2; ++s) {
-                    u32x4 pw; pw.x = cvt_pk_bf16(S[kb][8 * s], S[kb][8 * s + 1]); pw.y = cvt_pk_bf16(S[kb][8 * s + 2], S[kb][8 * s + 3]); pw.z = cvt_pk_bf16(S[kb][8 * s + 4], S[kb][8 * s + 5]); pw.w = cvt_pk_bf16(S[kb][8 * s + 6], S[kb][8 * s + 7]);
-                    const bf16x8 pf = __builtin_bit_cast(bf16x8, pw);
-#pragma unroll
-                    for (int d = 0; d < 4; ++d) {
-                        const LAS unsigned char* vp = Vb + (32 * kb + 16 * s) * VSTR + d * 64;
-                        const s16x4 lo = vtr(vp), hh = vtr(vp + 8 * VSTR);
-                        const bf16x8 vf = __builtin_shufflevector(lo, hh, 0, 1, 2, 3, 4, 5, 6, 7);
-                        O[d] = __builtin_amdgcn_mfma_f32_32x32x16_bf16(vf, pf, O[d], 0, 0, 0);
-                    }
-                }
+            if (__builtin_amdgcn_ballot_w64(alpha != 1.0f) != 0ull) {
+#pragma unroll
+                for (int d = 0; d < 4; ++d)
+#pragma unroll
+                    for (int i = 0; i < 16; ++i) O[d][i] *= alpha;
+            }
+#pragma unroll
+            for (int g = 0; g < 4; ++g) {
+                if (g + 1 < 4) { if (g & 1) ATT_VF(fa, g + 1); else ATT_VF(fb, g + 1); }
+                const int kb = g >> 1, s = g & 1;
+                u32x4 pw; pw.x = cvt_pk_bf16(S[kb][8 * s], S[kb][8 * s + 1]); pw.y = cvt_pk_bf16(S[kb][8 * s + 2], S[kb][8 * s + 3]); pw.z = cvt_pk_bf16(S[kb][8 * s + 4], S[kb][8 * s + 5]); pw.w = cvt_pk_bf16(S[kb][8 * s + 6], S[kb][8 * s + 7]);
+                const bf16x8 pf = __builtin_bit_cast(bf16x8, pw);
+                __builtin_amdgcn_sched_barrier(0);
+#pragma unroll
+                for (int d = 0; d < 4; ++d) O[d] = __builtin_amdgcn_mfma_f32_32x32x16_bf16((g & 1) ? fb[d] : fa[d], pf, O[d], 0, 0, 0);
+                __builtin_amdgcn_sched_barrier(0);
+            }
         }
     }
+#undef ATT_TB
 #undef ATT_LOAD
 #undef ATT_STORE
+#undef ATT_BAR
+#undef ATT_KF
+#undef ATT_VF
     lsum += __shfl_xor(lsum, 32);
     const float inv = 1.0f / lsum;
     bf16_t* op = J.O + (size_t)(J.q0 + wid * 32 + l32) * J.ldo + 4 * hi;
@@ -382,7 +417,6 @@
         for (int j = 0; j < 4; ++j) { u32x2 w; w.x = cvt_pk_bf16(O[d][4 * j] * inv, O[d][4 * j + 1] * inv); w.y = cvt_pk_bf16(O[d][4 * j + 2] * inv, O[d][4 * j + 3] * inv);
             *(u32x2*)(op + 32 * d + 8 * j) = w; }
 }
-
 
 #define XB_TMO      128
 #define XB_XCNT(j)  (256  + 64 * (j))
@@ -449,6 +483,9 @@
     const float* in[21]; float* out; unsigned char* ws; int ph_lo, ph_hi;
 };
 constexpr int NPHASE = 18;
+#ifndef PROBE_MASK
+#define PROBE_MASK 0x0
+#endif
 #ifndef MK_EN
 #define MK_EN 0xFFFF
 #endif
@@ -498,7 +535,7 @@
 }
 
 typedef const __attribute__((address_space(4))) Args* KArgP;
-__device__ __forceinline__ void run_phase(const int ph, LAS unsigned char* lds, const KArgP ap0, const int G, const int bx) {
+__device__ __forceinline__ void run_phase(const int ph, LAS unsigned char* lds, const KArgP ap0, const int G, const int bx, const int rep) {
         int tid = threadIdx.x; asm volatile("" : "+v"(tid));
         const int lane = tid & 63, wave = __builtin_amdgcn_readfirstlane(tid >> 6);
         KArgP ap = ap0; asm volatile("" : "+s"(ap));
@@ -536,9 +573,13 @@
 #define XMID ((float*)(ws + WS_XMID))
 #define X1 ((float*)(ws + WS_X1))
 #define YSLAB ((float*)(ws + WS_YS))
+#define KMB ((bf16_t*)(ws + WS_KM))
+#define VMB ((bf16_t*)(ws + WS_VM))
+#define NKMB ((bf16_t*)(ws + WS_NKM))
+#define NVMB ((bf16_t*)(ws + WS_NVM))
         if (ph == 0) { if (EN(0)) {
-            for (int i = bx * 512 + tid; i < 8192; i += G * 512) ctl[i] = 0u;
-            for (int i = bx * 512 + tid; i < 2 * MTOT * 2; i += G * 512) SSQ[i] = 0.f;
+            if (rep == 0) for (int i = bx * 512 + tid; i < 8192; i += G * 512) ctl[i] = 0u;
+            if (rep == 0) for (int i = bx * 512 + tid; i < 2 * MTOT * 2; i += G * 512) SSQ[i] = 0.f;
             {
                 LAS float* sL = (LAS float*)lds; LAS float* red = (LAS float*)(lds + 40960);
                 if (bx < 192) {
@@ -606,47 +647,50 @@
             const int nMpost = last ? 32 : 36;
             if (sub == 0) { if (EN(2)) {
                 pg8::Gemm g{XM, (const bf16_t*)(wl + W_IN), DM, DM, DM, 1 << 30, 0}; pg8::StaticOrder S; S.init(36, 20, G, bx, DM / 64);
-                EpiZ E{Z, ssq}; pg8::gemm_phase(lds, g, S, E, tid);
+                EpiZ E{Z, ssq, KMB, NKMB, NVMB}; pg8::gemm_phase(lds, g, S, E, tid);
             } } else if (sub == 1) { if (EN(3)) {
                 pg8::Gemm g{Z + ZC_Q, (const bf16_t*)(wl + W_QKV), ZLD, 512, 512, 6, 512 * 2}; pg8::StaticOrder S; S.init(36, 12, G, bx, 512 / 64);
-                EpiQKV E{QKV, ssq}; pg8::gemm_phase(lds, g, S, E, tid);
+                EpiQKV E{QKV, ssq, KMB, VMB}; pg8::gemm_phase(lds, g, S, E, tid);
             } } else if (sub == 2) { if (EN(4)) {
-                unsigned* ctr = ctl + 64 * (1 + l);
-                const int nctxq = last ? 0 : 24, nconv = last ? 128 : 144;
-                const int J_NA = 192, J_MC = 384, J_NC = J_MC + nctxq, J_CV = J_NC + nctxq, J_END = J_CV + nconv;
+                unsigned* ctr0 = ctl + 64 * (8 + 8 * (l + 2 * rep));
+                const int nctxq = last ? 0 : 3, nconv = last ? 16 : 18;
+                const int J_NA = 24, J_MC = 48, J_NC = J_MC + nctxq, J_CV = J_NC + nctxq, J_END = J_CV + nconv;
                 LAS int* jobslot = (LAS int*)(lds + JOB_OFF);
+                const int myx = (int)(xb_xcc_id() & 7u);
+                int xi = 0;
                 for (;;) {
+                    const int xq = (myx + xi) & 7;
                     __syncthreads();
-                    if (tid == 0) *jobslot = (int)atomicAdd(ctr, 1u);
+                    if (tid == 0) *jobslot = (int)atomicAdd(ctr0 + 64 * xq, 1u);
                     __syncthreads();
                     const int job = __builtin_amdgcn_readfirstlane(*jobslot);
-                    if (job >= J_END) break;
+                    if (job >= J_END) { if (++xi == 8) break; continue; }
                     int tj = tid; asm volatile("" : "+v"(tj));
-                    AttnJob J; J.R0 = 0; J.krow_lo = 0; J.rpb = nullptr; J.ldo = DM;
-                    if (job < J_NA) {
-                        const int b = job / 48, h = (job / 8) % 6, qb = job % 8;
-                        J.Q = QKV + h * 256; J.ldq = QLD; J.Kn = QKV + 1536 + h * 256; J.ldk = QLD; J.Kr = Z + ZC_KR; J.ldkr = ZLD; J.V = QKV + 1536 + h * 256 + 128; J.ldv = QLD;
-                        J.O = MIX + h * 128; J.q0 = b * SEQ + qb * 256; J.ctx_base = NLAT + b * CTXL; J.nctx_tiles = 4; J.lat_base = b * SEQ; J.nlat_tiles = 32;
-                        if (EN(10)) attn_unit<192, false>(lds, J, tj);
-                    } else if (job < J_MC) {
-                        const int j = job - J_NA, b = j / 48, h = (j / 8) % 6, rb = j % 8, R0 = 4 * rb;
-                        const int klo = min(max(R0 - 4, 0), 24), khi = min(max(R0 - 1, 0), 24) + 7;
-                        J.Q = Z + ZC_NQ + h * 128; J.ldq = ZLD; J.Kn = Z + ZC_NK + h * 128; J.ldk = ZLD; J.Kr = nullptr; J.ldkr = 0; J.V = Z + ZC_NV + h * 128; J.ldv = ZLD;
-                        J.O = MIX + 1280 + h * 128; J.q0 = b * SEQ + 256 * rb; J.ctx_base = NLAT + b * CTXL; J.nctx_tiles = 4; J.lat_base = b * SEQ + 64 * klo; J.nlat_tiles = khi - klo + 1;
-                        J.R0 = R0; J.krow_lo = klo; J.rpb = na_rpb + ((size_t)l * 6 + h) * 15 * 31;
-                        if (EN(11)) attn_unit<128, true>(lds, J, tj);
-                    } else if (job < J_NC) {
-                        const int j = job - J_MC, b = j / 6, h = j % 6;
-                        J.Q = QKV + h * 256; J.ldq = QLD; J.Kn = QKV + 1536 + h * 256; J.ldk = QLD; J.Kr = Z + ZC_KR; J.ldkr = ZLD; J.V = QKV + 1536 + h * 256 + 128; J.ldv = QLD;
-                        J.O = MIX + h * 128; J.q0 = NLAT + b * CTXL; J.ctx_base = NLAT + b * CTXL; J.nctx_tiles = 4; J.lat_base = 0; J.nlat_tiles = 0;
-                        if (EN(10)) attn_unit<192, false>(lds, J, tj);
-                    } else if (job < J_CV) {
-                        const int j = job - J_NC, b = j / 6, h = j % 6;
-                        J.Q = Z + ZC_NQ + h * 128; J.ldq = ZLD; J.Kn = Z + ZC_NK + h * 128; J.ldk = ZLD; J.Kr = nullptr; J.ldkr = 0; J.V = Z + ZC_NV + h * 128; J.ldv = ZLD;
-                        J.O = MIX + 1280 + h * 128; J.q0 = NLAT + b * CTXL; J.ctx_base = NLAT + b * CTXL; J.nctx_tiles = 4; J.lat_base = 0; J.nlat_tiles = 0;
-                        if (EN(12)) attn_unit<128, false>(lds, J, tj);
+                    if (job < J_CV) {
+                        AttnJob J; J.ldo = DM; J.nctx_tiles = 4;
+                        const bool ismla = (job < J_NA) || (job >= J_MC && job < J_NC);
+                        int b, h, sub;
+                        {
+                            int pair;
+                            if (job < J_NA) { pair = xq + 8 * (job >> 3); sub = job & 7; }
+                            else if (job < J_MC) { pair = xq + 8 * ((job - J_NA) >> 3); sub = (job - J_NA) & 7; }
+                            else { pair = xq + 8 * ((job < J_NC) ? job - J_MC : job - J_NC); sub = -1; }
+                            b = pair / 6; h = pair % 6;
+                        }
+                        J.ctx_base = 0; J.q0 = sub < 0 ? NLAT + b * CTXL : b * SEQ + sub * 256;
+                        if (ismla) {
+                            J.Q = QKV + h * 256; J.ldq = QLD; J.Kn = KMB + (size_t)(b * 6 + h) * NKEY * 192; J.ldk = 192; J.Kr = J.Kn + 128; J.ldkr = 192; J.V = VMB + (size_t)(b * 6 + h) * NKEY * 128; J.ldv = 128;
+                            J.O = MIX + h * 128; J.lat_base = CTXL; J.nlat_tiles = sub < 0 ? 0 : 32; J.R0 = 0; J.krow_lo = 0; J.rpb = nullptr;
+                            if (EN(10)) attn_unit<192, false>(lds, J, tj);
+                        } else {
+                            const int R0 = sub < 0 ? 0 : 4 * sub, klo = min(max(R0 - 4, 0), 24), khi = min(max(R0 - 1, 0), 24) + 7;
+                            J.Q = Z + ZC_NQ + h * 128; J.ldq = ZLD; J.Kn = NKMB + (size_t)(b * 6 + h) * NKEY * 128; J.ldk = 128; J.Kr = nullptr; J.ldkr = 0; J.V = NVMB + (size_t)(b * 6 + h) * NKEY * 128; J.ldv = 128;
+                            J.O = MIX + 1280 + h * 128; J.lat_base = CTXL + 64 * klo; J.nlat_tiles = sub < 0 ? 0 : khi - klo + 1;
+                            J.R0 = R0; J.krow_lo = klo; J.rpb = na_rpb + ((size_t)l * 6 + h) * 15 * 31;
+                            if (EN(11)) attn_unit<128, true>(lds, J, tj);
+                        }
                     } else {
-                        const int cj = job - J_CV; const float* cw = conv_w + (size_t)l * 3 * 512;
+                        const int cj = xq + 8 * (job - J_CV); const float* cw = conv_w + (size_t)l * 3 * 512;
                         for (int it = tj; it < 64 * 64; it += 512) {
                             const int row = cj * 64 + (it >> 6), ch = (it & 63) * 8;
                             const int pos = row < NLAT ? (row & (SEQ - 1)) : ((row - NLAT) & (CTXL - 1)), len = row < NLAT ? SEQ : CTXL;
@@ -710,7 +754,7 @@
     if (threadIdx.x == 0) { bst[0] = 0u; bst[1] = 0u; }
     __syncthreads();
     XcdBarrier xb; xb.bar = (unsigned*)(ap0->ws + WS_CTL) + 4096; xb.x = 0; xb.st = bst;
-#define RUN(k) if (lo <= (k) && (k) < hi_ph) { run_phase((k), lds, ap0, G, bx); if ((k) + 1 < hi_ph) { if ((k) == lo) { grid.sync(); xb = xcd_barrier_post(xb.bar, bst); } else xcd_barrier(xb); } }
+#define RUN(k) if (lo <= (k) && (k) < hi_ph) { run_phase((k), lds, ap0, G, bx, 0); if (((PROBE_MASK) >> (k)) & 1) { if ((k) != lo) xcd_barrier(xb); else __syncthreads(); run_phase((k), lds, ap0, G, bx, 1); } if ((k) + 1 < hi_ph) { if ((k) == lo) { grid.sync(); xb = xcd_barrier_post(xb.bar, bst); } else xcd_barrier(xb); } }
     RUN(0) RUN(1) RUN(2) RUN(3) RUN(4) RUN(5) RUN(6) RUN(7) RUN(8) RUN(9) RUN(10) RUN(11) RUN(12) RUN(13) RUN(14) RUN(15) RUN(16) RUN(17)
 #undef RUN
 }
```
